# Optimization experiments

Hardware: AMD Instinct MI355X
Metric: run time of the kernel (lower is better)

## Reference

```python
"""Interleaved hybrid streaming-encoder trunk (4 layers).

Layer i uses token mixer (i mod 2): even layers run the Conformer convolution
module (pointwise + GLU -> causal depthwise conv, width 31 -> LayerNorm over
channels -> swish -> pointwise); odd layers run a causal multi-scale pooling
mixer (four channel groups, trailing mean over 2/4/8/16 positions minus the
token, per-group linear map, per-channel scale). Every layer is followed by a
dense squared-ReLU MLP. Pre-RMSNorm before each sub-layer, plain residual adds,
final RMSNorm.

Input : x (BATCH, SEQ, D_MODEL) float32 plus per-layer parameters.
Output: (BATCH, SEQ, D_MODEL).
"""
import jax, jax.numpy as jnp
from jax import lax

D_MODEL = 1024
BATCH = 8
SEQ = 2048
DEPTH = 4

N_MIXERS = 2
CONV_WIDTH = 31
POOL_WINDOWS = (2, 4, 8, 16)
N_POOL_GROUPS = len(POOL_WINDOWS)
GROUP_WIDTH = D_MODEL // N_POOL_GROUPS
D_FF = 4 * D_MODEL
N_CONV_LAYERS = (DEPTH + 1) // 2
N_POOL_LAYERS = DEPTH // 2
EPS = 1e-6


def rmsnorm(x, g):
    xf = x.astype(jnp.float32)
    y = xf * lax.rsqrt(jnp.mean(xf * xf, axis=-1, keepdims=True) + EPS)
    return (y * g.astype(jnp.float32)).astype(x.dtype)


def layernorm(x, g, b):
    xf = x.astype(jnp.float32)
    mu = jnp.mean(xf, axis=-1, keepdims=True)
    var = jnp.mean(jnp.square(xf - mu), axis=-1, keepdims=True)
    y = (xf - mu) * lax.rsqrt(var + EPS)
    return (y * g.astype(jnp.float32) + b.astype(jnp.float32)).astype(x.dtype)


def conformer_conv(h, w1, b1, w_dw, b_dw, ln_g, ln_b, w2, b2):
    u = jnp.einsum('bsd,de->bse', h, w1) + b1
    a, gate = jnp.split(u, 2, axis=-1)
    u = a * jax.nn.sigmoid(gate)
    u = lax.conv_general_dilated(
        u, w_dw[:, None, :].astype(u.dtype),
        window_strides=(1,), padding=[(CONV_WIDTH - 1, 0)],
        dimension_numbers=('NWC', 'WIO', 'NWC'),
        feature_group_count=D_MODEL) + b_dw
    u = jax.nn.silu(layernorm(u, ln_g, ln_b))
    return jnp.einsum('bsd,de->bse', u, w2) + b2


def pool_mixer(h, w_grp, b_grp, scale):
    S = h.shape[1]
    hf = h.astype(jnp.float32)
    cs = jnp.concatenate([jnp.zeros_like(hf[:, :1]), jnp.cumsum(hf, axis=1)], axis=1)
    pos = jnp.arange(S)
    outs = []
    for g, w in enumerate(POOL_WINDOWS):
        sl = slice(g * GROUP_WIDTH, (g + 1) * GROUP_WIDTH)
        lo = jnp.maximum(pos + 1 - w, 0)
        cnt = (pos + 1 - lo).astype(jnp.float32)[None, :, None]
        mean = (cs[:, pos + 1, sl] - cs[:, lo, sl]) / cnt
        outs.append(mean - hf[..., sl])
    p = jnp.concatenate(outs, axis=-1).astype(h.dtype)
    p = p.reshape(p.shape[0], S, N_POOL_GROUPS, GROUP_WIDTH)
    y = jnp.einsum('bsgc,gcd->bsgd', p, w_grp) + b_grp
    return y.reshape(h.shape) * scale


def sqrelu_mlp(h, w1, w2):
    u = jax.nn.relu(jnp.einsum('bsd,df->bsf', h, w1))
    return jnp.einsum('bsf,fd->bsd', u * u, w2)


def setup_inputs(seed: int = 0) -> dict:
    key = jax.random.key(seed)
    ks = jax.random.split(key, 20)
    f = jnp.float32
    D, F, NC, NP, G, GW = D_MODEL, D_FF, N_CONV_LAYERS, N_POOL_LAYERS, N_POOL_GROUPS, GROUP_WIDTH
    nrm = lambda k, s, sc: jax.random.normal(k, s, f) * sc
    return {
        "x": jax.random.normal(ks[0], (BATCH, SEQ, D), f),
        "norm_mix": 1.0 + nrm(ks[1], (DEPTH, D), 0.05),
        "norm_mlp": 1.0 + nrm(ks[2], (DEPTH, D), 0.05),
        "conv_w1": nrm(ks[3], (NC, D, 2 * D), D ** -0.5),
        "conv_b1": nrm(ks[4], (NC, 2 * D), 0.02),
        "conv_dw": nrm(ks[5], (NC, CONV_WIDTH, D), CONV_WIDTH ** -0.5),
        "conv_dwb": nrm(ks[6], (NC, D), 0.02),
        "conv_ln_g": 1.0 + nrm(ks[7], (NC, D), 0.05),
        "conv_ln_b": nrm(ks[8], (NC, D), 0.02),
        "conv_w2": nrm(ks[9], (NC, D, D), D ** -0.5),
        "conv_b2": nrm(ks[10], (NC, D), 0.02),
        "pool_w": nrm(ks[11], (NP, G, GW, GW), GW ** -0.5),
        "pool_b": nrm(ks[12], (NP, G, GW), 0.02),
        "pool_scale": 1.0 + nrm(ks[13], (NP, D), 0.1),
        "mlp_w1": nrm(ks[14], (DEPTH, D, F), D ** -0.5),
        "mlp_w2": nrm(ks[15], (DEPTH, F, D), F ** -0.5),
        "final_norm": 1.0 + nrm(ks[16], (D,), 0.05),
    }


def reference(x, norm_mix, norm_mlp, conv_w1, conv_b1, conv_dw, conv_dwb,
              conv_ln_g, conv_ln_b, conv_w2, conv_b2, pool_w, pool_b,
              pool_scale, mlp_w1, mlp_w2, final_norm):
    h = x
    ic, ip = 0, 0
    for i in range(DEPTH):
        hn = rmsnorm(h, norm_mix[i])
        if i % N_MIXERS == 0:
            mix = conformer_conv(hn, conv_w1[ic], conv_b1[ic], conv_dw[ic], conv_dwb[ic],
                                 conv_ln_g[ic], conv_ln_b[ic], conv_w2[ic], conv_b2[ic])
            ic += 1
        else:
            mix = pool_mixer(hn, pool_w[ip], pool_b[ip], pool_scale[ip])
            ip += 1
        h = h + mix
        h = h + sqrelu_mlp(rmsnorm(h, norm_mlp[i]), mlp_w1[i], mlp_w2[i])
    return rmsnorm(h, final_norm)
```

## Files before the change

kernel.hip:

```cpp
#include <hip/hip_runtime.h>
#include <cstdio>
#include <cstdint>
#include <type_traits>

#ifndef MK_PROBE
#define MK_PROBE 0
#endif
#ifndef MK_SHARE
#define MK_SHARE 0
#endif
#ifndef MK_EPI_DEPTH
#define MK_EPI_DEPTH 2
#endif
#ifndef MK_LDS2X
#define MK_LDS2X 0
#endif
#ifndef MK_EPI_OVL
#define MK_EPI_OVL 1
#endif
#ifndef MK_BAL
#define MK_BAL 1
#endif
#ifndef MK_PIPE
#define MK_PIPE 0
#endif
#ifndef MK_FUSE_POOL
#define MK_FUSE_POOL 1
#endif
#ifndef MK_PER_PHASE
#define MK_PER_PHASE 0
#endif

namespace pg8 {
#define PG8_LAS __attribute__((address_space(3)))
typedef unsigned short bf16_t;
typedef short bf16x8 __attribute__((ext_vector_type(8)));
typedef float f32x4 __attribute__((ext_vector_type(4)));
typedef unsigned u32x4 __attribute__((ext_vector_type(4)));
typedef unsigned u32x2 __attribute__((ext_vector_type(2)));
constexpr int BM = 256, BK = 64, HALF = 128, HTB = HALF * BK * 2  , STAGE_BYTES = 8 * HTB, NXCD = 8, WGM = 8;

__host__ __device__ __forceinline__ int lds_byte(int r, int c) { const int st = (r >> 4) * 2 + (c >> 5), rr = r & 15, cc = c & 31, ob = rr * 64 + cc * 2; return st * 1024 + (ob ^ (((ob >> 9) & 1) << 5)); }
__host__ __device__ __forceinline__ void stage_rc(int b, int& R, int& C) { const int st = b / 1024, sb = b % 1024, swz = sb ^ (((sb >> 9) & 1) << 5); R = (st >> 1) * 16 + swz / 64; C = (st & 1) * 32 + (swz % 64) / 2; }
__host__ __device__ __forceinline__ int perm32(int rho) { const int n = rho >> 4, i = rho & 15; return 8 * (i >> 2) + 4 * n + (i & 3); }

__device__ __forceinline__ int lane_now() { unsigned z = 0u; asm volatile("" : "+v"(z)); return (int)__builtin_amdgcn_mbcnt_hi(~0u, __builtin_amdgcn_mbcnt_lo(~0u, z)); }
struct Unit { int pm, pn; };
struct Gemm { const bf16_t* A; const bf16_t* Bt; int M, N, K; size_t a_pn_stride, a_bstride; };

struct StaticOrder {
    int nM, nN, nwg, G, c;
    __host__ __device__ void init(int M, int N, int G_, int c_) { nM = M / BM; nN = N / BM; nwg = nM * nN; G = G_; c = c_; }
    __host__ __device__ bool next(int i, Unit& u) const {
        const long L = (long)i * G + c; if (L >= nwg) return false;
        int wgid = (int)L; { const int q = nwg / NXCD, r = nwg % NXCD, xcd = wgid % NXCD, off = wgid / NXCD; wgid = (xcd < r ? xcd * (q + 1) : r * (q + 1) + (xcd - r) * q) + off; }
        const int nig = WGM * nN, gid = wgid / nig, fm = gid * WGM, gsz = (nM - fm) < WGM ? (nM - fm) : WGM;
        u.pm = fm + ((wgid % nig) % gsz); u.pn = (wgid % nig) / gsz; return true;
    }
    __device__ __forceinline__ void a_ready(const Unit&) const {}
    __device__ __forceinline__ void done(const Unit&) const {}
    static constexpr bool TWICE = false;
};
struct TwiceOrder : StaticOrder {
    __host__ __device__ bool next(int i, Unit& u) const { return StaticOrder::next(i >> 1, u); }
    static constexpr bool TWICE = true;
};

__device__ __forceinline__ unsigned cvt_pk_bf16(float lo, float hi) { unsigned r; asm volatile("v_cvt_pk_bf16_f32 %0, %1, %2" : "=v"(r) : "v"(lo), "v"(hi)); return r; }
constexpr float RMS_EPS = 1e-6f;

__device__ __forceinline__ void rows_rstd(const float* ss, int pm, PG8_LAS float* tab, int wr, int fr, int t, bool rebuild, float (&rs)[2][4]) {
    if (rebuild) {
        const int row = t >> 1, hf = t & 1;
        const f32x4* p = (const f32x4*)(ss + ((size_t)pm * BM + row) * 16 + 8 * hf);
        const f32x4 a = p[0], b = p[1]; float s = ((a[0] + a[1]) + (a[2] + a[3])) + ((b[0] + b[1]) + (b[2] + b[3]));
        s += __shfl_xor(s, 1);
        if (hf == 0) tab[row] = rsqrtf(s * (1.0f / 1024.0f) + RMS_EPS);
        asm volatile("s_waitcnt lgkmcnt(0)" ::: "memory"); __builtin_amdgcn_s_barrier(); asm volatile("" ::: "memory");
    }
#pragma unroll
    for (int ai = 0; ai < 2; ++ai)
#pragma unroll
        for (int m = 0; m < 4; ++m) rs[ai][m] = tab[ai * HALF + wr * 64 + m * 16 + fr];
}


struct EpiGlu {
    static constexpr bool PERM = true, AFTER_DRAIN = false;
    bf16_t* U; const float* bias; const float* ss; PG8_LAS float* tab;
    __device__ __forceinline__ void operator()(const f32x4 (&acc)[2][2][4][2], const Unit& u, int wr, int wc, int fr, int fq, int tid, int& tab_pm) const {
        const int row0 = u.pm * BM + wr * 64 + fr, col0 = u.pn * HALF + wc * 32 + 8 * fq;
        float rs[2][4]; rows_rstd(ss, u.pm, tab, wr, fr, tid, tab_pm != u.pm, rs); tab_pm = u.pm;
        f32x4 ba[2], bg[2];
#pragma unroll
        for (int n = 0; n < 2; ++n) { ba[n] = *(const f32x4*)(bias + col0 + 4 * n); bg[n] = *(const f32x4*)(bias + 1024 + col0 + 4 * n); }
#pragma unroll
        for (int ai = 0; ai < 2; ++ai)
#pragma unroll
            for (int m = 0; m < 4; ++m) { const float r = rs[ai][m]; float o[8];
#pragma unroll
                for (int n = 0; n < 2; ++n)
#pragma unroll
                    for (int i = 0; i < 4; ++i) { const float a = acc[ai][0][m][n][i] * r + ba[n][i], g = acc[ai][1][m][n][i] * r + bg[n][i];
                        o[4 * n + i] = a * __builtin_amdgcn_rcpf(1.0f + __builtin_amdgcn_exp2f(g * -1.44269504089f)); }
                u32x4 w; w.x = cvt_pk_bf16(o[0], o[1]); w.y = cvt_pk_bf16(o[2], o[3]); w.z = cvt_pk_bf16(o[4], o[5]); w.w = cvt_pk_bf16(o[6], o[7]);
                { const int row = row0 + ai * HALF + m * 16; *(u32x4*)(U + (size_t)(row >> 11) * (16u << 19) + (size_t)(row & 2047) * 1024 + col0) = w; } }
    }
};
struct EpiRelu2 {
    static constexpr bool PERM = true, AFTER_DRAIN = false;
    bf16_t* T; int ldc; const float* ss; PG8_LAS float* tab;
    __device__ __forceinline__ void operator()(const f32x4 (&acc)[2][2][4][2], const Unit& u, int wr, int wc, int fr, int fq, int tid, int& tab_pm) const {
        const int row0 = u.pm * BM + wr * 64 + fr, col0 = u.pn * BM + wc * 32 + 8 * fq;
        float rs[2][4]; rows_rstd(ss, u.pm, tab, wr, fr, tid, tab_pm != u.pm, rs); tab_pm = u.pm;
#pragma unroll
        for (int ai = 0; ai < 2; ++ai)
#pragma unroll
            for (int m = 0; m < 4; ++m) { const float r = rs[ai][m]; bf16_t* rowp = T + (size_t)(row0 + ai * HALF + m * 16) * ldc + col0;
#pragma unroll
                for (int bj = 0; bj < 2; ++bj) { f32x4 v0 = acc[ai][bj][m][0] * r, v1 = acc[ai][bj][m][1] * r;
#pragma unroll
                    for (int i = 0; i < 4; ++i) { v0[i] = fmaxf(v0[i], 0.f); v1[i] = fmaxf(v1[i], 0.f); }
                    v0 = v0 * v0; v1 = v1 * v1;
                    u32x4 w; w.x = cvt_pk_bf16(v0[0], v0[1]); w.y = cvt_pk_bf16(v0[2], v0[3]); w.z = cvt_pk_bf16(v1[0], v1[1]); w.w = cvt_pk_bf16(v1[2], v1[3]);
                    *(u32x4*)(rowp + bj * HALF) = w; } }
    }
};
struct EpiRes {
    static constexpr bool PERM = true, AFTER_DRAIN = false;
    bf16_t* hb; const float* bias; const float* bscale; float* ss; const bf16_t* hin;
    __device__ __forceinline__ void operator()(const f32x4 (&acc)[2][2][4][2], const Unit& u, int wr, int wc, int fr, int fq, int tid, int& tab_pm) const {
        const int row0 = u.pm * BM + wr * 64 + fr, col0 = u.pn * BM + wc * 32 + 8 * fq;
        f32x4 bv[2][2] = {{{0.f, 0.f, 0.f, 0.f}, {0.f, 0.f, 0.f, 0.f}}, {{0.f, 0.f, 0.f, 0.f}, {0.f, 0.f, 0.f, 0.f}}};
        if (bias) {
            const float* bs = bscale ? bscale : bias;
            f32x4 b[2][2], c[2][2];
#pragma unroll
            for (int bj = 0; bj < 2; ++bj)
#pragma unroll
                for (int n = 0; n < 2; ++n) { b[bj][n] = *(const f32x4*)(bias + col0 + bj * HALF + 4 * n); c[bj][n] = *(const f32x4*)(bs + col0 + bj * HALF + 4 * n); }
#pragma unroll
            for (int bj = 0; bj < 2; ++bj)
#pragma unroll
                for (int n = 0; n < 2; ++n) bv[bj][n] = bscale ? b[bj][n] * c[bj][n] : b[bj][n];
        }
        constexpr int DEPTH = MK_EPI_DEPTH;
        u32x4 pre[8][2];
#pragma unroll
        for (int g = 0; g < DEPTH; ++g)
#pragma unroll
            for (int bj = 0; bj < 2; ++bj) pre[g][bj] = *(const u32x4*)(hin + (size_t)(row0 + (g >> 2) * HALF + (g & 3) * 16) * 1024 + col0 + bj * HALF);
#pragma unroll
        for (int g = 0; g < 8; ++g) { const int ai = g >> 2, m = g & 3; const int row = row0 + ai * HALF + m * 16; const size_t off = (size_t)row * 1024 + col0; float q = 0.f;
            if (g + DEPTH < 8) {
#pragma unroll
                for (int bj = 0; bj < 2; ++bj) pre[g + DEPTH][bj] = *(const u32x4*)(hin + (size_t)(row0 + ((g + DEPTH) >> 2) * HALF + ((g + DEPTH) & 3) * 16) * 1024 + col0 + bj * HALF); }
#pragma unroll
            for (int bj = 0; bj < 2; ++bj) { const u32x4 o = pre[g][bj];
                f32x4 v0 = {__uint_as_float(o.x << 16), __uint_as_float(o.x & 0xffff0000u), __uint_as_float(o.y << 16), __uint_as_float(o.y & 0xffff0000u)};
                f32x4 v1 = {__uint_as_float(o.z << 16), __uint_as_float(o.z & 0xffff0000u), __uint_as_float(o.w << 16), __uint_as_float(o.w & 0xffff0000u)};
                v0 = v0 + acc[ai][bj][m][0] + bv[bj][0]; v1 = v1 + acc[ai][bj][m][1] + bv[bj][1];
                u32x4 w; w.x = cvt_pk_bf16(v0[0], v0[1]); w.y = cvt_pk_bf16(v0[2], v0[3]); w.z = cvt_pk_bf16(v1[0], v1[1]); w.w = cvt_pk_bf16(v1[2], v1[3]);
                *(u32x4*)(hb + off + bj * HALF) = w;
                q += (v0[0] * v0[0] + v0[1] * v0[1]) + (v0[2] * v0[2] + v0[3] * v0[3]) + (v1[0] * v1[0] + v1[1] * v1[1]) + (v1[2] * v1[2] + v1[3] * v1[3]); }
            q += __shfl_xor(q, 16); q += __shfl_xor(q, 32);
            if (fq == 0) ss[(size_t)row * 16 + u.pn * 4 + wc] = q; }
    }
};

template <class Epi, class Sched, bool ALIGN_EPI = false, bool SP2 = false>
__device__ __forceinline__ void gemm_phase(PG8_LAS unsigned char* lds, const Gemm g, const Sched& S, const Epi& E, const int tid) {
    const int wid = __builtin_amdgcn_readfirstlane(tid >> 6), lane = tid & 63, wr = wid >> 2, wc = wid & 3, fr = lane & 15, fq = lane >> 4;
    const int K = g.K, nt = K / BK;
    unsigned voffA[2], voffB[2];
#pragma unroll
    for (int i = 0; i < 2; ++i) { int R, C; stage_rc(tid * 16 + i * 8192, R, C); const int Rb = Epi::PERM ? ((R & ~31) + perm32(R & 31)) : R;
        voffA[i] = (unsigned)(R * K + C) * 2u; voffB[i] = (unsigned)(Rb * K + C) * 2u; }
    const unsigned kstep = (unsigned)(BK * 2), hstep = (unsigned)(HALF * K * 2), tstep = 2 * hstep;
    const unsigned pstep = (unsigned)(32 * K * 2);
    const __amdgpu_buffer_rsrc_t srdA = __builtin_amdgcn_make_buffer_rsrc((void*)g.A, (short)0, 0x7fffffff, 0x00020000), srdB = __builtin_amdgcn_make_buffer_rsrc((void*)g.Bt, (short)0, 0x7fffffff, 0x00020000);
    const unsigned ldsw = (unsigned)wid * 1024u;
    const int aoff = lds_byte(wr * 64 + fr, fq * 8), boff = lds_byte(wc * 32 + fr, fq * 8);
#define PG8_SA(b, h) (((b) * 2 + (h)) * HTB)
#define PG8_SB(b, h) ((4 + (b) * 2 + (h)) * HTB)
#define PG8_STAGE(bufoff, srd, soff, voff) do { _Pragma("unroll") for (int _i = 0; _i < 2; ++_i) \
        __builtin_amdgcn_raw_ptr_buffer_load_lds(srd, (PG8_LAS unsigned*)(lds + (bufoff) + ldsw + _i * 8192), 16, (voff)[_i], (soff), 0, 0); } while (0)
#define PG8_LDA1(dst, b, h) do { _Pragma("unroll") for (int m = 0; m < 4; ++m) _Pragma("unroll") for (int k = 0; k < 2; ++k) dst[m][k] = *(const PG8_LAS bf16x8*)(lds + PG8_SA(b, h) + aoff + m * 2048 + k * 1024); } while (0)
#if MK_LDS2X
#define PG8_LDA(dst, b, h) do { PG8_LDA1(dst, b, h); _Pragma("unroll") for (int m = 0; m < 4; ++m) _Pragma("unroll") for (int k = 0; k < 2; ++k) asm volatile("" : "+v"(dst[m][k])); asm volatile("" ::: "memory"); PG8_LDA1(dst, b, h); } while (0)
#else
#define PG8_LDA(dst, b, h) PG8_LDA1(dst, b, h)
#endif
#define PG8_LDB(dst, b, h) do { _Pragma("unroll") for (int n = 0; n < 2; ++n) _Pragma("unroll") for (int k = 0; k < 2; ++k) dst[n][k] = *(const PG8_LAS bf16x8*)(lds + PG8_SB(b, h) + boff + n * 2048 + k * 1024); } while (0)
#define PG8_MMA(ai, bj, At, Bt) do { __builtin_amdgcn_s_setprio(1); _Pragma("unroll") for (int m = 0; m < 4; ++m) _Pragma("unroll") for (int n = 0; n < 2; ++n) _Pragma("unroll") for (int k = 0; k < 2; ++k) \
        acc[ai][bj][m][n] = __builtin_amdgcn_mfma_f32_16x16x32_bf16(Bt[n][k], At[m][k], acc[ai][bj][m][n], 0, 0, 0); __builtin_amdgcn_s_setprio(0); } while (0)
#define PG8_WAIT_V(n) asm volatile("s_waitcnt vmcnt(" #n ")" ::: "memory")
#define PG8_WAIT_L(n) asm volatile("s_waitcnt lgkmcnt(" #n ")" ::: "memory")
#define PG8_BAR __builtin_amdgcn_s_barrier()
#define PG8_SCHED __builtin_amdgcn_sched_barrier(0)
    Unit cur, nxt; int ui = 0, tab_pm = -1;
    if (!S.next(0, cur)) return;
    f32x4 acc[2][2][4][2];
#pragma unroll
    for (int a = 0; a < 2; ++a)
#pragma unroll
        for (int b = 0; b < 2; ++b)
#pragma unroll
            for (int m = 0; m < 4; ++m)
#pragma unroll
                for (int n = 0; n < 2; ++n) acc[a][b][m][n] = (f32x4){0.f, 0.f, 0.f, 0.f};
    constexpr bool PIPE = SP2 && (MK_PIPE != 0);
    bf16x8 At[4][2], B0[2][2], B1[2][2]; bf16x8 Au[PIPE ? 4 : 1][2];
#define PG8_STAGE4(b, pa, pb) do { PG8_STAGE(PG8_SB(b, 0), srdB, (pb), voffB); PG8_STAGE(PG8_SB(b, 1), srdB, (pb) + hstep, voffB); PG8_STAGE(PG8_SA(b, 0), srdA, (pa), voffA); PG8_STAGE(PG8_SA(b, 1), srdA, (pa) + hstep, voffA); } while (0)
    unsigned cA = (unsigned)(cur.pm >> 3) * (unsigned)g.a_bstride + (unsigned)(cur.pm & 7) * tstep + (unsigned)cur.pn * (unsigned)g.a_pn_stride, cB = (unsigned)cur.pn * tstep;
    S.a_ready(cur);
    if constexpr (PIPE) {
        PG8_STAGE4(0, cA, cB); PG8_STAGE4(1, cA + kstep, cB + kstep);
        PG8_WAIT_V(8); PG8_BAR;
    } else if constexpr (SP2) {
        PG8_STAGE(PG8_SB(0, 0), srdB, cB, voffB); PG8_STAGE(PG8_SB(0, 1), srdB, cB + hstep, voffB); PG8_STAGE(PG8_SA(0, 0), srdA, cA, voffA); PG8_STAGE(PG8_SA(0, 1), srdA, cA + hstep, voffA);
        if (wr == 1) PG8_BAR;
        PG8_WAIT_V(2); PG8_BAR;
        if constexpr (MK_BAL != 0) { PG8_STAGE(PG8_SB(1, 0), srdB, cB + kstep, voffB); PG8_STAGE(PG8_SB(1, 1), srdB, cB + hstep + kstep, voffB); PG8_WAIT_V(4); PG8_BAR; }
        else {
        PG8_STAGE(PG8_SB(1, 0), srdB, cB + kstep, voffB); PG8_STAGE(PG8_SA(1, 0), srdA, cA + kstep, voffA); PG8_STAGE(PG8_SB(1, 1), srdB, cB + hstep + kstep, voffB);
        PG8_WAIT_V(6); PG8_BAR; }
    } else {
        PG8_STAGE(PG8_SB(0, 0), srdB, cB, voffB); PG8_STAGE(PG8_SA(0, 0), srdA, cA, voffA); PG8_STAGE(PG8_SB(0, 1), srdB, cB + hstep, voffB); PG8_STAGE(PG8_SA(0, 1), srdA, cA + hstep, voffA);
        if (wr == 1) PG8_BAR;
        PG8_WAIT_V(4); PG8_BAR;
        PG8_STAGE(PG8_SB(1, 0), srdB, cB + kstep, voffB); PG8_STAGE(PG8_SA(1, 0), srdA, cA + kstep, voffA); PG8_STAGE(PG8_SB(1, 1), srdB, cB + hstep + kstep, voffB);
        PG8_WAIT_V(6); PG8_BAR;
    }
    for (;;) {
        const bool has_next = S.next(ui + 1, nxt);
        const unsigned nA = has_next ? (unsigned)(nxt.pm >> 3) * (unsigned)g.a_bstride + (unsigned)(nxt.pm & 7) * tstep + (unsigned)nxt.pn * (unsigned)g.a_pn_stride : cA, nB = has_next ? (unsigned)nxt.pn * tstep : cB;
        if constexpr (PIPE) { PG8_LDA(At, 0, 0); PG8_LDB(B0, 0, 0); PG8_LDB(B1, 0, 1); PG8_SCHED; }
#pragma clang loop unroll(disable)
        for (int t = 0; t < nt; t += 2) {
            const bool last = (t == nt - 2);
            const unsigned a1 = cA + (unsigned)(t + 1) * kstep;
            const unsigned a2 = last ? nA : cA + (unsigned)(t + 2) * kstep, b2 = last ? nB : cB + (unsigned)(t + 2) * kstep;
            const unsigned a3 = a2 + kstep, b3 = b2 + kstep;
            if (last && has_next) S.a_ready(nxt);
            if constexpr (PIPE) {
#define PG8_KT(b, pa, pb, rn) do { \
            PG8_LDA(Au, b, 1); PG8_SCHED; \
            PG8_MMA(0, 0, At, B0); PG8_SCHED; \
            PG8_WAIT_L(0); PG8_WAIT_V(0); PG8_BAR; PG8_SCHED; \
            if (wr == 0) { PG8_STAGE(PG8_SB(b, 0), srdB, (pb), voffB); PG8_STAGE(PG8_SB(b, 1), srdB, (pb) + hstep, voffB); } PG8_SCHED; \
            PG8_MMA(0, 1, At, B1); PG8_SCHED; \
            if (rn) PG8_LDA(At, (b) ^ 1, 0); \
            if (wr == 0) { PG8_STAGE(PG8_SA(b, 0), srdA, (pa), voffA); PG8_STAGE(PG8_SA(b, 1), srdA, (pa) + hstep, voffA); } else { PG8_STAGE(PG8_SB(b, 0), srdB, (pb), voffB); PG8_STAGE(PG8_SB(b, 1), srdB, (pb) + hstep, voffB); } PG8_SCHED; \
            PG8_MMA(1, 0, Au, B0); PG8_SCHED; \
            if (rn) PG8_LDB(B0, (b) ^ 1, 0); \
            if (wr == 1) { PG8_STAGE(PG8_SA(b, 0), srdA, (pa), voffA); PG8_STAGE(PG8_SA(b, 1), srdA, (pa) + hstep, voffA); } PG8_SCHED; \
            PG8_MMA(1, 1, Au, B1); PG8_SCHED; \
            if (rn) PG8_LDB(B1, (b) ^ 1, 1); PG8_SCHED; } while (0)
            PG8_KT(0, a2, b2, true);
            PG8_KT(1, a3, b3, !last);
#undef PG8_KT
            } else if constexpr (SP2 && MK_BAL != 0) {
            PG8_LDB(B0, 0, 0); PG8_LDB(B1, 0, 1); PG8_SCHED; PG8_LDA(At, 0, 0); PG8_STAGE(PG8_SA(1, 0), srdA, a1, voffA); PG8_STAGE(PG8_SA(1, 1), srdA, a1 + hstep, voffA);
            PG8_WAIT_V(8); PG8_WAIT_L(0); PG8_BAR; PG8_MMA(0, 0, At, B0); PG8_MMA(0, 1, At, B1); PG8_BAR; PG8_SCHED;
            PG8_LDA(At, 0, 1); PG8_STAGE(PG8_SB(0, 0), srdB, b2, voffB); PG8_STAGE(PG8_SB(0, 1), srdB, b2 + hstep, voffB);
            PG8_WAIT_V(6); PG8_WAIT_L(0); PG8_BAR; PG8_MMA(1, 0, At, B0); PG8_MMA(1, 1, At, B1); PG8_BAR; PG8_SCHED;
            PG8_LDB(B0, 1, 0); PG8_LDB(B1, 1, 1); PG8_SCHED; PG8_LDA(At, 1, 0); PG8_STAGE(PG8_SA(0, 0), srdA, a2, voffA); PG8_STAGE(PG8_SA(0, 1), srdA, a2 + hstep, voffA);
            PG8_WAIT_V(8); PG8_WAIT_L(0); PG8_BAR; PG8_MMA(0, 0, At, B0); PG8_MMA(0, 1, At, B1); PG8_BAR; PG8_SCHED;
            PG8_LDA(At, 1, 1); PG8_STAGE(PG8_SB(1, 0), srdB, b3, voffB); PG8_STAGE(PG8_SB(1, 1), srdB, b3 + hstep, voffB);
            PG8_WAIT_V(6); PG8_WAIT_L(0); PG8_BAR; PG8_MMA(1, 0, At, B0); PG8_MMA(1, 1, At, B1); PG8_BAR; PG8_SCHED;
            } else if constexpr (SP2) {
            const bool landed = MK_EPI_OVL && t == 0 && ui > 0;
            PG8_LDB(B0, 0, 0); PG8_LDB(B1, 0, 1); PG8_SCHED; PG8_LDA(At, 0, 0); PG8_STAGE(PG8_SA(1, 1), srdA, a1 + hstep, voffA);
            if (!landed) PG8_WAIT_V(8); PG8_WAIT_L(0); PG8_BAR; PG8_MMA(0, 0, At, B0); PG8_MMA(0, 1, At, B1); PG8_BAR; PG8_SCHED;
            PG8_LDA(At, 0, 1); PG8_STAGE(PG8_SB(0, 0), srdB, b2, voffB); PG8_STAGE(PG8_SB(0, 1), srdB, b2 + hstep, voffB); PG8_STAGE(PG8_SA(0, 0), srdA, a2, voffA);
            if (!landed) PG8_WAIT_V(8); PG8_WAIT_L(0); PG8_BAR; PG8_MMA(1, 0, At, B0); PG8_MMA(1, 1, At, B1); PG8_BAR; PG8_SCHED;
            PG8_LDB(B0, 1, 0); PG8_LDB(B1, 1, 1); PG8_SCHED; PG8_LDA(At, 1, 0); PG8_STAGE(PG8_SA(0, 1), srdA, a2 + hstep, voffA);
            if (!landed) PG8_WAIT_V(8); PG8_WAIT_L(0); PG8_BAR; PG8_MMA(0, 0, At, B0); PG8_MMA(0, 1, At, B1); PG8_BAR; PG8_SCHED;
            PG8_LDA(At, 1, 1); PG8_STAGE(PG8_SB(1, 0), srdB, b3, voffB); PG8_STAGE(PG8_SB(1, 1), srdB, b3 + hstep, voffB); PG8_STAGE(PG8_SA(1, 0), srdA, a3, voffA);
            PG8_WAIT_V(8); PG8_WAIT_L(0); PG8_BAR; PG8_MMA(1, 0, At, B0); PG8_MMA(1, 1, At, B1); PG8_BAR; PG8_SCHED;
            } else {
            PG8_LDB(B0, 0, 0); PG8_SCHED; PG8_LDA(At, 0, 0); PG8_STAGE(PG8_SA(1, 1), srdA, a1 + hstep, voffA);
            PG8_WAIT_L(8); PG8_BAR; PG8_WAIT_L(0); PG8_MMA(0, 0, At, B0); PG8_BAR; PG8_SCHED;
            PG8_LDB(B1, 0, 1); PG8_STAGE(PG8_SB(0, 0), srdB, b2, voffB);
            PG8_BAR; PG8_WAIT_L(0); PG8_MMA(0, 1, At, B1); PG8_BAR;
            PG8_LDA(At, 0, 1); PG8_STAGE(PG8_SA(0, 0), srdA, a2, voffA);
            PG8_BAR; PG8_WAIT_L(0); PG8_MMA(1, 0, At, B0); PG8_BAR; PG8_SCHED;
            PG8_STAGE(PG8_SB(0, 1), srdB, b2 + hstep, voffB);
            PG8_WAIT_V(6); PG8_BAR; PG8_MMA(1, 1, At, B1); PG8_BAR;
            PG8_LDB(B0, 1, 0); PG8_SCHED; PG8_LDA(At, 1, 0); PG8_STAGE(PG8_SA(0, 1), srdA, a2 + hstep, voffA);
            PG8_WAIT_L(8); PG8_BAR; PG8_WAIT_L(0); PG8_MMA(0, 0, At, B0); PG8_BAR; PG8_SCHED;
            PG8_LDB(B1, 1, 1); PG8_STAGE(PG8_SB(1, 0), srdB, b3, voffB);
            PG8_BAR; PG8_WAIT_L(0); PG8_MMA(0, 1, At, B1); PG8_BAR;
            PG8_LDA(At, 1, 1); PG8_STAGE(PG8_SA(1, 0), srdA, a3, voffA);
            PG8_BAR; PG8_WAIT_L(0); PG8_MMA(1, 0, At, B0); PG8_BAR; PG8_SCHED;
            PG8_STAGE(PG8_SB(1, 1), srdB, b3 + hstep, voffB);
            PG8_WAIT_V(6); PG8_BAR; PG8_MMA(1, 1, At, B1); PG8_BAR;
            }
        }
        if constexpr (ALIGN_EPI && !PIPE) { if (wr == 0) PG8_BAR; }
        if constexpr (SP2 && !PIPE && MK_EPI_OVL && MK_BAL == 0) { if (has_next) PG8_WAIT_V(0); }
        if constexpr (!Epi::AFTER_DRAIN) { if (!Sched::TWICE || (ui & 1)) { const int le = lane_now(); E(acc, cur, wr, wc, le & 15, le >> 4, wid * 64 + le, tab_pm); S.done(cur); } }
        if (!has_next) break;
#pragma unroll
        for (int a = 0; a < 2; ++a)
#pragma unroll
            for (int b = 0; b < 2; ++b)
#pragma unroll
                for (int m = 0; m < 4; ++m)
#pragma unroll
                    for (int n = 0; n < 2; ++n) acc[a][b][m][n] = (f32x4){0.f, 0.f, 0.f, 0.f};
        cur = nxt; cA = nA; cB = nB; ++ui;
        if constexpr (ALIGN_EPI && !PIPE) { if (wr == 1) PG8_BAR; }
    }
    PG8_WAIT_V(0);
    if constexpr (!ALIGN_EPI && !PIPE) { if (wr == 0) PG8_BAR; }
    PG8_BAR;
#undef PG8_SA
#undef PG8_SB
#undef PG8_STAGE
#undef PG8_STAGE4
#undef PG8_LDA
#undef PG8_LDA1
#undef PG8_LDB
#undef PG8_MMA
#undef PG8_WAIT_V
#undef PG8_WAIT_L
#undef PG8_BAR
#undef PG8_SCHED
}

struct PoolSrc { const bf16_t* hb; const float* ss; };
__device__ __forceinline__ void pool_issue(unsigned (&x)[31], const __amdgpu_buffer_rsrc_t srd, unsigned soff, unsigned loff, bool above_zero) {
#pragma unroll
    for (int i = 0; i < 31; ++i) { unsigned v = __builtin_amdgcn_raw_buffer_load_b32(srd, (int)loff, (int)(soff + (unsigned)i * 2048u), 0); if (i < 15 && above_zero) v = 0u; x[i] = v; }
}
template <int W> __device__ __forceinline__ void pool_finish(const unsigned (&x)[31], const PG8_LAS float* tabr, PG8_LAS unsigned char* alo, PG8_LAS unsigned char* ahi, int R0, unsigned azv) {
    asm volatile("" : "+v"(azv)); const bool az = azv != 0u;
    typedef float f32x2 __attribute__((ext_vector_type(2)));
    const PG8_LAS float* tr = tabr + 16 + R0 - (W - 1);
#define PGF_HN(i) ((f32x2){__uint_as_float(x[16 - W + (i)] << 16), __uint_as_float(x[16 - W + (i)] & 0xffff0000u)} * tr[(i)])
    f32x2 win[W];
    f32x2 S = {0.f, 0.f};
#pragma unroll
    for (int i = 0; i < W; ++i) { win[i] = PGF_HN(i); S += win[i]; }
#pragma unroll
    for (int r = 0; r < 16; ++r) { const float inv = (r + 1 < W && az) ? 1.0f / (float)(r + 1) : 1.0f / (float)W;
        const f32x2 p = S * inv - win[(W - 1 + r) % W];
        *(PG8_LAS unsigned*)((r < 8 ? alo : ahi) + (r & 7) * 64) = cvt_pk_bf16(p.x, p.y);
        if (r < 15) { const f32x2 nw = PGF_HN(W + r); S += nw - win[r % W]; win[r % W] = nw; } }
#undef PGF_HN
}
template <class Epi, class Sched>
__device__ __forceinline__ void pool_gemm_phase(PG8_LAS unsigned char* lds, const bf16_t* Bt, const PoolSrc ps, const Sched& S, const Epi& E, const int tid) {
    const int wid = __builtin_amdgcn_readfirstlane(tid >> 6), lane = tid & 63, wr = wid >> 2, wc = wid & 3, fr = lane & 15, fq = lane >> 4;
    constexpr int K = 256;
    unsigned voffB[2];
#pragma unroll
    for (int i = 0; i < 2; ++i) { int R, C; stage_rc(tid * 16 + i * 8192, R, C); const int Rb = (R & ~31) + perm32(R & 31); voffB[i] = (unsigned)(Rb * K + C) * 2u; }
    const unsigned kstep = (unsigned)(BK * 2), hstep = (unsigned)(HALF * K * 2), tstep = 2 * hstep;
    const unsigned ldsw = (unsigned)wid * 1024u;
    const int aoff = lds_byte(wr * 64 + fr, fq * 8), boff = lds_byte(wc * 32 + fr, fq * 8);
    PG8_LAS float* const tabr = (PG8_LAS float*)(lds + STAGE_BYTES + 2048);
#define PGF_SA(b, h) (((b) * 2 + (h)) * HTB)
#define PGF_SB(b, h) ((4 + (b) * 2 + (h)) * HTB)
#define PGF_STAGE(bufoff, soff) do { _Pragma("unroll") for (int _i = 0; _i < 2; ++_i) \
        __builtin_amdgcn_raw_ptr_buffer_load_lds(srdB, (PG8_LAS unsigned*)(lds + (bufoff) + ldsw + _i * 8192), 16, voffB[_i], (soff), 0, 0); } while (0)
    const __amdgpu_buffer_rsrc_t srdB = __builtin_amdgcn_make_buffer_rsrc((void*)Bt, (short)0, 0x7fffffff, 0x00020000);
    const __amdgpu_buffer_rsrc_t srdH = __builtin_amdgcn_make_buffer_rsrc((void*)(ps.hb - 16 * 1024), (short)0, 0x7fffffff, 0x00020000);
    const int cp = tid & 31, R0 = (tid >> 5) * 16;
    const int stA = ((R0 >> 4) & 7) * 2 + (cp >> 4), hA = R0 >> 7, cb = (cp & 15) * 4;
    Unit cur; f32x4 acc[2][2][4][2]; bf16x8 At[4][2], B0[2][2]; int tab_pm = -1;
#pragma unroll 1
    for (int ui = 0; S.next(ui, cur); ++ui) {
        const int g = cur.pn, P = cur.pm, sq = (P & 7) * 256; const bool zero_above = (P & 7) == 0;
        int tq = tid; asm volatile("" : "+v"(tq));
        const bool trow = tq < 272 && !(tq < 16 && zero_above);
        f32x4 p0 = {0.f, 0.f, 0.f, 0.f}, p1 = p0, p2 = p0, p3 = p0;
        if (trow) { const f32x4* p = (const f32x4*)(ps.ss + (size_t)(P * BM + tq - 16) * 16); p0 = p[0]; p1 = p[1]; p2 = p[2]; p3 = p[3]; }
        __builtin_amdgcn_sched_barrier(0);
        const unsigned cB = (unsigned)g * tstep;
        PGF_STAGE(PGF_SB(0, 0), cB); PGF_STAGE(PGF_SB(0, 1), cB + hstep);
        const unsigned ub0 = (unsigned)((P * BM + 1) * 2048 + g * 512);
        const unsigned loff = (unsigned)(R0 * 2048 + 4 * cp); const bool above_zero = zero_above && R0 == 0; const unsigned azv = above_zero ? 1u : 0u;
        unsigned x[31];
        pool_issue(x, srdH, ub0, loff, above_zero);
        __builtin_amdgcn_sched_barrier(0);
        if (tq < 272) { float r = 0.f;
            if (trow) { const float t = ((p0[0] + p0[1]) + (p0[2] + p0[3])) + ((p1[0] + p1[1]) + (p1[2] + p1[3])) + ((p2[0] + p2[1]) + (p2[2] + p2[3])) + ((p3[0] + p3[1]) + (p3[2] + p3[3]));
                r = rsqrtf(t * (1.0f / 1024.0f) + RMS_EPS); }
            tabr[tq] = r; }
        asm volatile("s_waitcnt lgkmcnt(0)" ::: "memory"); __builtin_amdgcn_s_barrier(); asm volatile("" ::: "memory");
#define PGF_FIN(bb) do { PG8_LAS unsigned char* ab = lds + PGF_SA((bb), hA) + stA * 1024; \
          PG8_LAS unsigned char* alo = ab + cb, * ahi = ab + 512 + (cb ^ 32);                        \
          if (g == 0) pool_finish<2>(x, tabr, alo, ahi, R0, azv); else if (g == 1) pool_finish<4>(x, tabr, alo, ahi, R0, azv); else if (g == 2) pool_finish<8>(x, tabr, alo, ahi, R0, azv); else pool_finish<16>(x, tabr, alo, ahi, R0, azv); } while (0)
#define PGF_MMA(bb) do { _Pragma("unroll") for (int ai = 0; ai < 2; ++ai) { \
                _Pragma("unroll") for (int m = 0; m < 4; ++m) _Pragma("unroll") for (int k = 0; k < 2; ++k) At[m][k] = *(const PG8_LAS bf16x8*)(lds + PGF_SA((bb), ai) + aoff + m * 2048 + k * 1024); \
                _Pragma("unroll") for (int bj = 0; bj < 2; ++bj) { \
                    _Pragma("unroll") for (int n = 0; n < 2; ++n) _Pragma("unroll") for (int k = 0; k < 2; ++k) B0[n][k] = *(const PG8_LAS bf16x8*)(lds + PGF_SB((bb), bj) + boff + n * 2048 + k * 1024); \
                    __builtin_amdgcn_s_setprio(1); \
                    _Pragma("unroll") for (int m = 0; m < 4; ++m) _Pragma("unroll") for (int n = 0; n < 2; ++n) _Pragma("unroll") for (int k = 0; k < 2; ++k) \
                        acc[ai][bj][m][n] = __builtin_amdgcn_mfma_f32_16x16x32_bf16(B0[n][k], At[m][k], acc[ai][bj][m][n], 0, 0, 0); \
                    __builtin_amdgcn_s_setprio(0); } } } while (0)
        PGF_FIN(0);
        if (wr == 1) pool_issue(x, srdH, ub0 + 128u, loff, above_zero);
        __builtin_amdgcn_sched_barrier(0);
#pragma unroll
        for (int a = 0; a < 2; ++a)
#pragma unroll
            for (int b = 0; b < 2; ++b)
#pragma unroll
                for (int m = 0; m < 4; ++m)
#pragma unroll
                    for (int n = 0; n < 2; ++n) acc[a][b][m][n] = (f32x4){0.f, 0.f, 0.f, 0.f};
#pragma unroll 1
        for (int kt = 0; kt < 4; ++kt) { const int b = kt & 1;
            asm volatile("s_waitcnt lgkmcnt(0)" ::: "memory"); if (wr == 0 || kt == 3) asm volatile("s_waitcnt vmcnt(0)" ::: "memory"); else asm volatile("s_waitcnt vmcnt(31)" ::: "memory");
            __builtin_amdgcn_s_barrier(); asm volatile("" ::: "memory");
            if (kt < 3) { PGF_STAGE(PGF_SB(b ^ 1, 0), cB + (unsigned)(kt + 1) * kstep); PGF_STAGE(PGF_SB(b ^ 1, 1), cB + hstep + (unsigned)(kt + 1) * kstep); }
            if (wr == 1 && kt < 3) PGF_FIN(b ^ 1);
            if (kt + wr < 3) pool_issue(x, srdH, ub0 + 128u * (unsigned)(kt + 1 + wr), loff, above_zero);
            __builtin_amdgcn_sched_barrier(0);
            PGF_MMA(b);
            __builtin_amdgcn_sched_barrier(0);
            if (wr == 0 && kt < 3) PGF_FIN(b ^ 1);
        }
#undef PGF_FIN
#undef PGF_MMA
        { const int le = lane_now(); E(acc, cur, wr, wc, le & 15, le >> 4, wid * 64 + le, tab_pm); }
        asm volatile("s_waitcnt vmcnt(0) lgkmcnt(0)" ::: "memory"); __builtin_amdgcn_s_barrier(); asm volatile("" ::: "memory");
    }
#undef PGF_SA
#undef PGF_SB
#undef PGF_STAGE
}
}

constexpr int NWAVES = 8;
constexpr int BATCH = 8, SEQ = 2048, D = 1024, FF = 4096, DEPTH = 4, CW = 31, NG = 4, GW = 256;
constexpr int M = BATCH * SEQ;
constexpr float LN_EPS = 1e-6f;

constexpr size_t MiB = 1u << 20;
constexpr size_t WS_CTL = 0, CTL_ZERO_BYTES = 64 * 1024;
constexpr size_t WS_SS = 1 * MiB;
constexpr size_t WS_WC1 = 10 * MiB;
constexpr size_t WS_WC2 = 18 * MiB;
constexpr size_t WS_WP = 22 * MiB;
constexpr size_t WS_WM1 = 23 * MiB;
constexpr size_t WS_WM2 = 55 * MiB;
constexpr size_t WS_HB = 87 * MiB;
constexpr size_t WS_T = 119 * MiB;
constexpr size_t SLAB = 16 * MiB;
constexpr size_t WS_U = WS_T, WS_V = WS_T + 4 * MiB, WS_P = WS_T + 8 * MiB;
constexpr size_t WS_END = 247 * MiB;
constexpr size_t OUT_HB2 = 64 * 1024;
constexpr int CW_BAR = 1024;

constexpr int RING_OFF = 0, RING_BYTES = 131072;
constexpr int LDSCTL_OFF = RING_BYTES, MISC_OFF = LDSCTL_OFF + 320;
constexpr int LDS_BYTES = 147456;

#define GAS __attribute__((address_space(1)))
#define LAS __attribute__((address_space(3)))
typedef unsigned short bf16;
typedef unsigned v4u __attribute__((ext_vector_type(4)));
typedef unsigned v2u __attribute__((ext_vector_type(2)));
typedef float f32x4 __attribute__((ext_vector_type(4)));
typedef GAS unsigned gu32;
#define RLX_AGENT __ATOMIC_RELAXED, __HIP_MEMORY_SCOPE_AGENT
#define LDS_WAIT() asm volatile("s_waitcnt lgkmcnt(0)" ::: "memory")
#define VM_WAIT() asm volatile("s_waitcnt vmcnt(0)" ::: "memory")
__device__ __forceinline__ unsigned pk2(float lo, float hi) { return pg8::cvt_pk_bf16(lo, hi); }
__device__ __forceinline__ float bflo(unsigned u) { return __uint_as_float(u << 16); }
__device__ __forceinline__ float bfhi(unsigned u) { return __uint_as_float(u & 0xffff0000u); }

#define XB_TMO      128
#define XB_XCNT(j)  (256  + 64 * (j))
#define XB_XSUB(j)  (1280 + 64 * (j))
#define XB_XGEN(j)  (2304 + 64 * (j))
#define XB_TOP      3328
#define XB_TOPGEN   3392
#define XCD_BAR_WORDS 3456
#define XB_SPIN_CAP (1u << 18)
__device__ __forceinline__ unsigned xb_ld(unsigned* p)              { return __hip_atomic_load(p, __ATOMIC_RELAXED, __HIP_MEMORY_SCOPE_AGENT); }
__device__ __forceinline__ unsigned xb_add(unsigned* p, unsigned v) { return __hip_atomic_fetch_add(p, v, __ATOMIC_RELAXED, __HIP_MEMORY_SCOPE_AGENT); }
__device__ __forceinline__ unsigned xb_xcc_id() { return (unsigned)__builtin_amdgcn_s_getreg((3 << 11) | 20) & 0xFu; }
#define XB_SPIN(cond, bar) do { unsigned _sp = 0; while (cond) { __builtin_amdgcn_s_sleep(1); \
    if ((++_sp & 255u) == 0u) { if (xb_ld(&(bar)[XB_TMO])) break; if (_sp > XB_SPIN_CAP) { atomicAdd(&(bar)[XB_TMO], 1u); break; } } } } while (0)
struct XcdBarrier { unsigned* bar; unsigned x; volatile LAS unsigned* st; };
__device__ __forceinline__ XcdBarrier xcd_barrier_post(unsigned* bar, volatile LAS unsigned* st) {
    XcdBarrier b; b.bar = bar; b.x = xb_xcc_id(); b.st = st;
    if (threadIdx.x == 0) (void)xb_add(&bar[XB_XCNT(b.x)], 1u);
    return b;
}
__device__ __forceinline__ void xcd_barrier_complete(unsigned* bar, unsigned x, unsigned& nloc, unsigned& nx) {
    const unsigned G = gridDim.x * gridDim.y * gridDim.z;
    unsigned sum, cnt, mine, sp = 0u;
    for (;;) {
        sum = 0u; cnt = 0u; mine = 0u;
#pragma unroll
        for (unsigned j = 0; j < 16; ++j) { const unsigned c = xb_ld(&bar[XB_XCNT(j)]); sum += c; cnt += (c > 0u) ? 1u : 0u; mine = (j == x) ? c : mine; }
        if (sum == G) break;
        __builtin_amdgcn_s_sleep(1);
        if ((++sp & 255u) == 0u) { if (xb_ld(&bar[XB_TMO])) break; if (sp > XB_SPIN_CAP) { atomicAdd(&bar[XB_TMO], 1u); break; } }
    }
    nloc = mine > 0u ? mine : 1u; nx = cnt > 0u ? cnt : 1u;
}
__device__ __forceinline__ void xcd_barrier(const XcdBarrier& b, bool t0) {
    asm volatile("s_waitcnt vmcnt(0)" ::: "memory");
    __syncthreads();
    if (t0) {
        unsigned* bar = b.bar;
        __builtin_amdgcn_s_waitcnt(0);
        unsigned nloc = b.st[0], nx = b.st[1];
        if (nloc == 0u) { xcd_barrier_complete(bar, b.x, nloc, nx); b.st[0] = nloc; b.st[1] = nx; }
        const unsigned old = xb_add(&bar[XB_XSUB(b.x)], 1u);
        const unsigned gen = old / nloc;
        if (old + 1u == (gen + 1u) * nloc) {
            __builtin_amdgcn_fence(__ATOMIC_RELEASE, "agent");
            asm volatile("s_waitcnt vmcnt(0)" ::: "memory");
            const unsigned og = xb_add(&bar[XB_TOP], 1u);
            const unsigned tg = og / nx;
            if (og + 1u == (tg + 1u) * nx) xb_add(&bar[XB_TOPGEN], 1u);
            else XB_SPIN(xb_ld(&bar[XB_TOPGEN]) == tg, bar);
            __builtin_amdgcn_fence(__ATOMIC_ACQUIRE, "agent");
            xb_add(&bar[XB_XGEN(b.x)], 1u);
            asm volatile("s_waitcnt vmcnt(0)" ::: "memory");
        } else {
            XB_SPIN(xb_ld(&bar[XB_XGEN(b.x)]) == gen, bar);
            __builtin_amdgcn_fence(__ATOMIC_ACQUIRE, "agent");
            asm volatile("s_waitcnt vmcnt(0)" ::: "memory");
        }
    }
    __syncthreads();
}

constexpr int CW_XCC = 8192;
constexpr int CW_GRP = 8192 + 512;
constexpr int CW_GTMO = 8192 + 512 + 64 * 8;
__device__ __forceinline__ void group_barrier(unsigned* ctl, int gx, int ng, bool same_xcd, bool t0) {
    asm volatile("s_waitcnt vmcnt(0)" ::: "memory");
    __syncthreads();
    if (t0) {
        if (!same_xcd) { __builtin_amdgcn_fence(__ATOMIC_RELEASE, "agent"); }
        asm volatile("s_waitcnt vmcnt(0)" ::: "memory");
        unsigned* cnt = ctl + CW_GRP + 64 * gx;
        const unsigned old = xb_add(cnt, 1u);
        const unsigned target = (old / (unsigned)ng + 1u) * (unsigned)ng;
        unsigned sp = 0u;
        while (xb_ld(cnt) < target) { __builtin_amdgcn_s_sleep(1);
            if ((++sp & 255u) == 0u) { if (xb_ld(ctl + CW_GTMO)) break; if (sp > XB_SPIN_CAP) { atomicAdd(ctl + CW_GTMO, 1u); break; } } }
        __builtin_amdgcn_fence(__ATOMIC_ACQUIRE, "agent");
        asm volatile("s_waitcnt vmcnt(0)" ::: "memory");
    }
    __syncthreads();
}

struct Args { const float* in[17]; float* out; unsigned char* ws; int ph_lo, ph_hi; };
typedef const __attribute__((address_space(4))) Args CArgs;
struct Frame {
    LAS unsigned char* lds;
    int tid, lane, wave, vcu, G;
    int gx, gj, ng, grouped;
};
__device__ __forceinline__ float wave_sum(float v) {
#pragma unroll
    for (int o = 1; o < 64; o <<= 1) v += __shfl_xor(v, o);
    return v;
}

struct P0Job { const float* W; const float* gk; const float* sn; bf16* WT; int ldw, K, drow0; };
__device__ __forceinline__ P0Job p0_decode(CArgs* ap, int it) {
    constexpr int I_C1 = 16 * 64, I_C2 = 16 * 32, I_P = 4 * 8, I_M1 = 16 * 128, I_M2 = 64 * 32;
    constexpr int E_C1 = 2 * I_C1, E_C2 = E_C1 + 2 * I_C2, E_P = E_C2 + 8 * I_P, E_M1 = E_P + 4 * I_M1;
    unsigned char* ws = ap->ws; P0Job j; j.gk = nullptr; j.sn = nullptr;
    if (it < E_C1) { const int l = it / I_C1, r = it % I_C1, kb = r / 64, nb = r % 64, n0 = 32 * nb, k0 = 64 * kb;
        const int bj = n0 >> 10, rem = n0 & 1023; j.drow0 = 256 * (rem >> 7) + 128 * bj + (rem & 127); j.ldw = 2 * D; j.K = D;
        j.W = ap->in[3] + (size_t)l * D * 2 * D + (size_t)k0 * (2 * D) + n0; j.gk = ap->in[1] + (2 * l) * D + k0; j.WT = (bf16*)(ws + WS_WC1) + (size_t)l * 2 * D * D + k0; }
    else if (it < E_C2) { const int q = it - E_C1, l = q / I_C2, r = q % I_C2, k0 = 64 * (r / 32), n0 = 32 * (r % 32); j.drow0 = n0; j.ldw = D; j.K = D;
        j.W = ap->in[9] + (size_t)l * D * D + (size_t)k0 * D + n0; j.WT = (bf16*)(ws + WS_WC2) + (size_t)l * D * D + k0; }
    else if (it < E_P) { const int q = it - E_C2, lg = q / I_P, l = lg >> 2, g = lg & 3, r = q % I_P, k0 = 64 * (r / 8), n0 = 32 * (r % 8); j.drow0 = g * GW + n0; j.ldw = GW; j.K = GW;
        j.W = ap->in[11] + (size_t)lg * GW * GW + (size_t)k0 * GW + n0; j.gk = ap->in[1] + (2 * l + 1) * D + g * GW + k0; j.sn = ap->in[13] + l * D + g * GW + n0; j.WT = (bf16*)(ws + WS_WP) + (size_t)l * D * GW + k0; }
    else if (it < E_M1) { const int q = it - E_P, l = q / I_M1, r = q % I_M1, k0 = 64 * (r / 128), n0 = 32 * (r % 128); j.drow0 = n0; j.ldw = FF; j.K = D;
        j.W = ap->in[14] + (size_t)l * D * FF + (size_t)k0 * FF + n0; j.gk = ap->in[2] + l * D + k0; j.WT = (bf16*)(ws + WS_WM1) + (size_t)l * D * FF + k0; }
    else { const int q = it - E_M1, l = q / I_M2, r = q % I_M2, k0 = 64 * (r / 32), n0 = 32 * (r % 32); j.drow0 = n0; j.ldw = D; j.K = FF;
        j.W = ap->in[15] + (size_t)l * D * FF + (size_t)k0 * D + n0; j.WT = (bf16*)(ws + WS_WM2) + (size_t)l * D * FF + k0; }
    return j;
}
__device__ __forceinline__ void p0_load(const P0Job& j, float (&v)[32], int lane) {
    const float* p = j.W + (size_t)(lane >> 5) * j.ldw + (lane & 31);
#pragma unroll
    for (int i = 0; i < 32; ++i) v[i] = p[(size_t)(2 * i) * j.ldw];
}
__device__ __forceinline__ void p0_finish(const P0Job& j, const float (&v)[32], LAS float* scr, int lane) {
#pragma unroll
    for (int i = 0; i < 32; ++i) scr[(2 * i + (lane >> 5)) * 33 + (lane & 31)] = v[i];
    const int c = lane & 7;
    f32x4 g0 = {1.f, 1.f, 1.f, 1.f}, g1 = g0;
    if (j.gk) { g0 = *(const f32x4*)(j.gk + 8 * c); g1 = *(const f32x4*)(j.gk + 8 * c + 4); }
    LDS_WAIT(); asm volatile("" ::: "memory");
#pragma unroll
    for (int jj = 0; jj < 4; ++jj) { const int n = (lane >> 3) + 8 * jj; const LAS float* s = scr + (8 * c) * 33 + n; const float sc = j.sn ? j.sn[n] : 1.0f;
        v4u o; o.x = pk2(s[0 * 33] * g0.x * sc, s[1 * 33] * g0.y * sc); o.y = pk2(s[2 * 33] * g0.z * sc, s[3 * 33] * g0.w * sc); o.z = pk2(s[4 * 33] * g1.x * sc, s[5 * 33] * g1.y * sc); o.w = pk2(s[6 * 33] * g1.z * sc, s[7 * 33] * g1.w * sc);
        *(GAS v4u*)(j.WT + (size_t)(j.drow0 + n) * j.K + 8 * c) = o; }
    LDS_WAIT(); asm volatile("" ::: "memory");
}
constexpr int P0_NITEMS = 2 * 16 * 64 + 2 * 16 * 32 + 8 * 4 * 8 + 4 * 16 * 128 + 4 * 64 * 32, P0_FIRST = 16 * 64;
__device__ __forceinline__ void p0_items(const Frame& F, CArgs* ap, int first, int last, int st) {
    LAS float* scr = (LAS float*)(F.lds + RING_OFF + F.wave * 16384);
    if (first < last) {
        float vc[32], vn[32];
        P0Job job = p0_decode(ap, first); p0_load(job, vc, F.lane);
        for (int it = first; it < last; it += st) {
            const int itn = (it + st < last) ? it + st : it;
            const P0Job jobn = p0_decode(ap, itn); p0_load(jobn, vn, F.lane);
            __builtin_amdgcn_sched_barrier(0);
            p0_finish(job, vc, scr, F.lane);
            job = jobn;
#pragma unroll
            for (int i = 0; i < 32; ++i) vc[i] = vn[i];
        }
    }
}
__device__ __forceinline__ void p0a_phase(const Frame& F, CArgs* ap) {
    const int gw = F.vcu * NWAVES + F.wave, NGW = F.G * NWAVES;
    { const float* x = ap->in[0]; bf16* hb = (bf16*)(ap->ws + WS_HB); float* ss0 = (float*)(ap->ws + WS_SS);
      const int mb = F.grouped ? SEQ * F.gx : 0, ms = F.grouped ? 2 * (F.gj * NWAVES + F.wave) : 2 * gw, mst = F.grouped ? 2 * F.ng * NWAVES : 2 * NGW, mc = F.grouped ? SEQ : M;
      for (int ml = ms; ml < mc; ml += mst) { const int m = mb + ml;
        const GAS f32x4* xr = (const GAS f32x4*)(x + (size_t)m * D) + F.lane;
        f32x4 v[8];
#pragma unroll
        for (int j = 0; j < 8; ++j) v[j] = xr[64 * j];
        float s0 = 0.f, s1 = 0.f;
#pragma unroll
        for (int j = 0; j < 4; ++j) { s0 += (v[j].x * v[j].x + v[j].y * v[j].y) + (v[j].z * v[j].z + v[j].w * v[j].w); s1 += (v[4 + j].x * v[4 + j].x + v[4 + j].y * v[4 + j].y) + (v[4 + j].z * v[4 + j].z + v[4 + j].w * v[4 + j].w); }
        s0 = wave_sum(s0); s1 = wave_sum(s1);
        GAS v2u* o8 = (GAS v2u*)(hb + (size_t)m * D) + F.lane;
#pragma unroll
        for (int j = 0; j < 8; ++j) { v2u w; w.x = pk2(v[j].x, v[j].y); w.y = pk2(v[j].z, v[j].w); o8[64 * j] = w; }
        if (F.lane < 32) ss0[(size_t)m * 16 + F.lane] = (F.lane == 0) ? s0 : (F.lane == 16 ? s1 : 0.f);
      } }
    p0_items(F, ap, gw, P0_FIRST, NGW);
}
constexpr int CW_WDONE = 8192 + 512 + 64 * 9;
__device__ __forceinline__ void p0b_phase(const Frame& F, CArgs* ap) {
    constexpr int NB = P0_NITEMS - P0_FIRST;
    if (F.grouped) {
#if MK_SHARE == 0
        const int c0 = F.gx * F.gx, c1 = (F.gx + 1) * (F.gx + 1), ct = 64;
#elif MK_SHARE == 1
        const int c0 = F.gx * (F.gx - 1) / 2, c1 = F.gx * (F.gx + 1) / 2, ct = 28;
#elif MK_SHARE == 2
        const int c0 = (F.gx - 1) * F.gx * (2 * F.gx - 1) / 6, c1 = F.gx * (F.gx + 1) * (2 * F.gx + 1) / 6, ct = 140;
#else
        const int c0 = F.gx * F.gx + 2 * F.gx, c1 = (F.gx + 1) * (F.gx + 1) + 2 * (F.gx + 1), ct = 80;
#endif
        const int i0 = P0_FIRST + (int)(((long)NB * c0) / ct), i1 = P0_FIRST + (int)(((long)NB * c1) / ct);
        p0_items(F, ap, i0 + F.gj * NWAVES + F.wave, i1, F.ng * NWAVES); }
    else p0_items(F, ap, P0_FIRST + F.vcu * NWAVES + F.wave, P0_NITEMS, F.G * NWAVES);
    VM_WAIT(); __syncthreads();
    if (F.tid == 0) { __builtin_amdgcn_fence(__ATOMIC_RELEASE, "agent"); asm volatile("s_waitcnt vmcnt(0)" ::: "memory"); xb_add((unsigned*)(ap->ws + WS_CTL) + CW_WDONE, 1u); }
}
__device__ __forceinline__ void wait_weights(unsigned* ctl, volatile LAS unsigned* wst, unsigned G, bool t0) {
    if (wst[0] == 0u) {
        if (t0) { unsigned sp = 0u;
            while (xb_ld(ctl + CW_WDONE) < G) { __builtin_amdgcn_s_sleep(2); if ((++sp & 255u) == 0u) { if (xb_ld(ctl + CW_GTMO)) break; if (sp > XB_SPIN_CAP) { atomicAdd(ctl + CW_GTMO, 1u); break; } } }
            __builtin_amdgcn_fence(__ATOMIC_ACQUIRE, "agent"); asm volatile("s_waitcnt vmcnt(0)" ::: "memory");
            wst[0] = 1u; }
        __syncthreads();
    }
}

__device__ __forceinline__ float wave_reduce32(float (&v)[32], int lane) {
#define WR_STEP(NN, BIT) { const bool hi = (lane & (BIT)) != 0; _Pragma("unroll") for (int i = 0; i < (NN); ++i) { const float send = hi ? v[i] : v[i + (NN)], keep = hi ? v[i + (NN)] : v[i]; v[i] = keep + __shfl_xor(send, (BIT)); } }
    WR_STEP(16, 32) WR_STEP(8, 16) WR_STEP(4, 8) WR_STEP(2, 4) WR_STEP(1, 2)
#undef WR_STEP
    return v[0] + __shfl_xor(v[0], 1);
}
typedef float f32x2 __attribute__((ext_vector_type(2)));
constexpr int CR = 8, CWIN = CR + CW - 1;
template <int SKIP> __device__ __forceinline__ void conv_fma(const unsigned (&xr)[CWIN], const f32x2 (&w)[CW], f32x2 (&acc)[CR]) {
#pragma unroll
    for (int i = SKIP; i < CWIN; ++i) {
        const f32x2 xv = {bflo(xr[i]), bfhi(xr[i])};
#pragma unroll
        for (int r = 0; r < CR; ++r) { const int j = i - r; if (j >= 0 && j < CW) acc[r] += xv * w[j]; }
    }
}
__device__ __forceinline__ float wave_reduce16(float (&v)[16], int lane) {
#define WR_STEP(NN, BIT) { const bool hi = (lane & (BIT)) != 0; _Pragma("unroll") for (int i = 0; i < (NN); ++i) { const float send = hi ? v[i] : v[i + (NN)], keep = hi ? v[i + (NN)] : v[i]; v[i] = keep + __shfl_xor(send, (BIT)); } }
    WR_STEP(8, 32) WR_STEP(4, 16) WR_STEP(2, 8) WR_STEP(1, 4)
#undef WR_STEP
    float t = v[0] + __shfl_xor(v[0], 2); return t + __shfl_xor(t, 1);
}
__device__ __forceinline__ void conv_phase(const Frame& F, CArgs* ap, int l) {
    const bf16* U = (const bf16*)(ap->ws + WS_U); bf16* V = (bf16*)(ap->ws + WS_V);
    const int ch = 128 * F.wave + 2 * F.lane;
    const float* wdw = ap->in[5] + (size_t)l * CW * D + ch;
    const f32x2 bdw = *(const f32x2*)(ap->in[6] + l * D + ch), lg = *(const f32x2*)(ap->in[7] + l * D + ch), lb = *(const f32x2*)(ap->in[8] + l * D + ch);
    LAS float* red = (LAS float*)(F.lds + RING_OFF);
    int par = 0;
    constexpr int NIT = M / 64, IPS = SEQ / 64, NCH = 64 / CR;
    const unsigned voff = (unsigned)ch * 2u;
    const int ib = F.grouped ? IPS * F.gx : 0, is = F.grouped ? F.gj : F.vcu, ist = F.grouped ? F.ng : F.G, ic = F.grouped ? IPS : NIT;
    for (int il = is; il < ic; il += ist) { const int item = ib + il;
        const int sq = (item % IPS) * 64;
        const char* ub = (const char*)U + (size_t)(item / IPS) * SLAB + ((ptrdiff_t)sq - (CW - 1)) * (D * 2);
        unsigned xc[CWIN], xn[CR];
#pragma unroll
        for (int i = 0; i < CWIN; ++i) xc[i] = *(const unsigned*)(ub + (ptrdiff_t)i * (D * 2) + voff);
        f32x2 w[CW];
#pragma unroll
        for (int j = 0; j < CW; ++j) w[j] = *(const f32x2*)(wdw + (size_t)j * D);
#pragma unroll 1
        for (int c = 0; c < NCH; ++c) {
            const int cn = c < NCH - 1 ? c + 1 : NCH - 1;
#pragma unroll
            for (int i = 0; i < CR; ++i) xn[i] = *(const unsigned*)(ub + (ptrdiff_t)(CR * cn + CW - 1 + i) * (D * 2) + voff);
            __builtin_amdgcn_sched_barrier(0);
            f32x2 acc[CR];
#pragma unroll
            for (int r = 0; r < CR; ++r) acc[r] = bdw;
            const int s0 = sq + CR * c;
            if (s0 >= 32) conv_fma<0>(xc, w, acc);
            else if (s0 == 24) conv_fma<6>(xc, w, acc);
            else if (s0 == 16) conv_fma<14>(xc, w, acc);
            else if (s0 == 8) conv_fma<22>(xc, w, acc);
            else conv_fma<30>(xc, w, acc);
            float v[2 * CR];
#pragma unroll
            for (int r = 0; r < CR; ++r) { const f32x2 cc = acc[r]; v[2 * r] = cc.x + cc.y; v[2 * r + 1] = cc.x * cc.x + cc.y * cc.y; }
            const float tot = wave_reduce16(v, F.lane);
            LAS float* redp = red + (par ? 256 : 0); par ^= 1;
            if ((F.lane & 3) == 0) redp[((F.lane >> 3) * 8 + F.wave) * 2 + ((F.lane >> 2) & 1)] = tot;
            __syncthreads();
            float mean_l, rstd_l;
            { const LAS f32x4* pr = (const LAS f32x4*)(redp + (F.lane & 7) * 16);
              const f32x4 p0 = pr[0], p1 = pr[1], p2 = pr[2], p3 = pr[3];
              mean_l = (((p0.x + p0.z) + (p1.x + p1.z)) + ((p2.x + p2.z) + (p3.x + p3.z))) * (1.0f / D);
              const float ex2 = (((p0.y + p0.w) + (p1.y + p1.w)) + ((p2.y + p2.w) + (p3.y + p3.w))) * (1.0f / D);
              rstd_l = rsqrtf(fmaxf(ex2 - mean_l * mean_l, 0.f) + LN_EPS); }
            bf16* vb = V + (size_t)(item / IPS) * (SLAB / 2) + ((size_t)sq + CR * c) * D + ch;
#pragma unroll
            for (int r = 0; r < CR; ++r) {
                const float mean = __uint_as_float(__builtin_amdgcn_readlane(__float_as_uint(mean_l), r)), rstd = __uint_as_float(__builtin_amdgcn_readlane(__float_as_uint(rstd_l), r));
                f32x2 y = (acc[r] - mean) * (lg * rstd) + lb;
#pragma unroll
                for (int i = 0; i < 2; ++i) y[i] = y[i] * __builtin_amdgcn_rcpf(1.0f + __builtin_amdgcn_exp2f(y[i] * -1.44269504089f));
                *(unsigned*)(vb + (size_t)r * D) = pk2(y.x, y.y);
            }
#pragma unroll
            for (int i = 0; i < CW - 1; ++i) xc[i] = xc[i + CR];
#pragma unroll
            for (int i = 0; i < CR; ++i) xc[CW - 1 + i] = xn[i];
        }
    }
}

constexpr int PR = 8;
template <int W> __device__ __forceinline__ void pool_item(const bf16* hb, const float* ss, bf16* P, int b, int g, int s0, int lane) {
    constexpr int NR = PR + W - 1;
    const bf16* hp = hb + (size_t)b * SEQ * D + g * GW + 4 * lane;
    v2u hr[NR];
#pragma unroll
    for (int i = 0; i < NR; ++i) { const int s = s0 - (W - 1) + i, sc = s < 0 ? 0 : s; hr[i] = *(const v2u*)(hp + (size_t)sc * D); }
    float rs;
    { const int s = s0 - (W - 1) + lane, sc = s < 0 ? 0 : (s >= SEQ ? SEQ - 1 : s); const f32x4* p = (const f32x4*)(ss + ((size_t)b * SEQ + sc) * 16);
      const f32x4 p0 = p[0], p1 = p[1], p2 = p[2], p3 = p[3];
      const float t = ((p0.x + p0.y) + (p0.z + p0.w)) + ((p1.x + p1.y) + (p1.z + p1.w)) + ((p2.x + p2.y) + (p2.z + p2.w)) + ((p3.x + p3.y) + (p3.z + p3.w));
      rs = rsqrtf(t * (1.0f / D) + pg8::RMS_EPS); }
    f32x4 hn[NR];
#pragma unroll
    for (int i = 0; i < NR; ++i) { const int s = s0 - (W - 1) + i; const float r = (s < 0) ? 0.f : __shfl(rs, i); const f32x4 hv = {bflo(hr[i].x), bfhi(hr[i].x), bflo(hr[i].y), bfhi(hr[i].y)}; hn[i] = hv * r; }
    bf16* pp = P + (size_t)b * (SLAB / 2) + ((size_t)g * SEQ + s0) * GW + 4 * lane;
#pragma unroll
    for (int r = 0; r < PR; ++r) { f32x4 sum = hn[r];
#pragma unroll
        for (int j = 1; j < W; ++j) sum += hn[r + j];
        const int s = s0 + r; const float inv = 1.0f / (float)((s + 1) < W ? (s + 1) : W);
        const f32x4 p = sum * inv - hn[r + W - 1];
        v2u o; o.x = pk2(p.x, p.y); o.y = pk2(p.z, p.w); *(v2u*)(pp + (size_t)r * GW) = o; }
}
__device__ __forceinline__ void pool_phase(const Frame& F, CArgs* ap, const float* ss) {
    const bf16* hf = (const bf16*)(ap->ws + WS_HB); bf16* P = (bf16*)(ap->ws + WS_P);
    const int gw = F.vcu * NWAVES + F.wave, NGW = F.G * NWAVES;
    constexpr int PIB = NG * (SEQ / PR);
    const int ib = F.grouped ? PIB * F.gx : 0, is = F.grouped ? F.gj * NWAVES + F.wave : gw, ist = F.grouped ? F.ng * NWAVES : NGW, ic = F.grouped ? PIB : BATCH * PIB;
    for (int il = is; il < ic; il += ist) { const int it = ib + il;
        const int g = it & 3, q = it >> 2, b = q / (SEQ / PR), s0 = (q % (SEQ / PR)) * PR;
        if (g == 0) pool_item<2>(hf, ss, P, b, 0, s0, F.lane);
        else if (g == 1) pool_item<4>(hf, ss, P, b, 1, s0, F.lane);
        else if (g == 2) pool_item<8>(hf, ss, P, b, 2, s0, F.lane);
        else pool_item<16>(hf, ss, P, b, 3, s0, F.lane);
    }
}

__device__ __forceinline__ void final_phase(const Frame& F, CArgs* ap, const float* ss) {
    const int gw = F.vcu * NWAVES + F.wave, NGW = F.G * NWAVES;
    const float* fn = ap->in[16]; float* out = ap->out; const bf16* hb = (const bf16*)(ap->ws + WS_HB);
    f32x4 gn[4];
#pragma unroll
    for (int j = 0; j < 4; ++j) gn[j] = *(const f32x4*)(fn + 4 * F.lane + 256 * j);
    const int mb = F.grouped ? SEQ * F.gx : 0, ms = F.grouped ? 2 * (F.gj * NWAVES + F.wave) : 2 * gw, mst = F.grouped ? 2 * F.ng * NWAVES : 2 * NGW, mc = F.grouped ? SEQ : M;
    for (int ml = ms; ml < mc; ml += mst) { const int m = mb + ml;
        float t = ss[(size_t)m * 16 + (F.lane & 31)];
        const GAS v2u* hr = (const GAS v2u*)(hb + (size_t)m * D) + F.lane;
        v2u raw[8];
#pragma unroll
        for (int j = 0; j < 8; ++j) raw[j] = hr[64 * j];
        t += __shfl_xor(t, 1); t += __shfl_xor(t, 2); t += __shfl_xor(t, 4); t += __shfl_xor(t, 8);
        const float rs0 = rsqrtf(__shfl(t, 0) * (1.0f / D) + pg8::RMS_EPS), rs1 = rsqrtf(__shfl(t, 16) * (1.0f / D) + pg8::RMS_EPS);
        GAS f32x4* ho = (GAS f32x4*)(out + (size_t)m * D) + F.lane;
#pragma unroll
        for (int j = 0; j < 8; ++j) { const f32x4 hv = {bflo(raw[j].x), bfhi(raw[j].x), bflo(raw[j].y), bfhi(raw[j].y)}; ho[64 * j] = hv * (j < 4 ? rs0 : rs1) * gn[j & 3]; }
    }
}

constexpr int NPH = 21;
constexpr int TAB_OFF = LDSCTL_OFF + 1024;
__global__ void __launch_bounds__(NWAVES * 64, 2) enc_fwd(Args args) {
    extern __shared__ __attribute__((aligned(16))) unsigned char lds[];
    LAS unsigned char* const ldsb = (LAS unsigned char*)lds;
    CArgs* ap = (CArgs*)__builtin_amdgcn_kernarg_segment_ptr();
    for (int u = threadIdx.x; u < (LDS_BYTES - LDSCTL_OFF) / 4; u += NWAVES * 64) ((LAS unsigned*)(ldsb + LDSCTL_OFF))[u] = 0u;
    __syncthreads();
#if !MK_PER_PHASE
    const XcdBarrier bar = xcd_barrier_post((unsigned*)(ap->ws + WS_CTL) + CW_BAR, (volatile LAS unsigned*)(ldsb + MISC_OFF) + 8);
    if (threadIdx.x == 0 && gridDim.x <= 256) __hip_atomic_store((unsigned*)(ap->ws + WS_CTL) + CW_XCC + blockIdx.x, bar.x + 1u, __ATOMIC_RELAXED, __HIP_MEMORY_SCOPE_AGENT);
    volatile LAS unsigned* const gst = (volatile LAS unsigned*)(ldsb + MISC_OFF) + 16;
#endif
    PG8_LAS float* const tab = (PG8_LAS float*)(ldsb + TAB_OFF);
    const int wave_s = __builtin_amdgcn_readfirstlane((int)threadIdx.x >> 6);
    const int ph_hi = ap->ph_hi;
    for (int ph = ap->ph_lo; ph < ph_hi; ++ph) {
      int nrep = 1;
      if (MK_PROBE) { const int r_ = (ph - 2) % 9; const bool mid = ph > 1 && ph < NPH - 1;
          if (((MK_PROBE & 1) && ph <= 1) || (mid && (((MK_PROBE & 2) && r_ == 0) || ((MK_PROBE & 4) && r_ == 1) || ((MK_PROBE & 8) && (r_ == 3 || r_ == 7)) || ((MK_PROBE & 16) && r_ == (MK_FUSE_POOL ? 6 : 5))))) nrep = 2; }
      for (int rep = 0; rep < nrep; ++rep) {
        asm volatile("" : "+s"(ap));
        int bid = blockIdx.x, G = gridDim.x;
        asm volatile("" : "+s"(bid), "+s"(G));
        Frame F; F.lds = ldsb; F.tid = 0; F.lane = 0; F.wave = wave_s; F.G = G;
#define MKF() do { F.lane = pg8::lane_now(); F.tid = wave_s * 64 + F.lane; } while (0)
        F.vcu = (G % 8 == 0) ? (bid % 8) * (G / 8) + bid / 8 : bid;
        F.grouped = (G == 256); F.gx = bid % 8; F.gj = bid / 8; F.ng = G / 8;
        unsigned char* const ws = ap->ws; float* const SS = (float*)(ws + WS_SS);
        volatile LAS unsigned* const wst = (volatile LAS unsigned*)(ldsb + MISC_OFF) + 20;
        if (ph >= 4) wait_weights((unsigned*)(ws + WS_CTL), wst, (unsigned)G, wave_s * 64 + pg8::lane_now() == 0);
        if (ph == 0) {
#ifndef NO_P0
            asm volatile("; MARK P0 begin"); MKF(); p0a_phase(F, ap); asm volatile("; MARK P0 end");
#endif
        }
        else if (ph == 1) {
#ifndef NO_P0
            MKF(); p0b_phase(F, ap);
#endif
        }
        else if (ph == NPH - 1) {
#ifndef NO_FINAL
            asm volatile("; MARK FINAL begin"); MKF(); final_phase(F, ap, SS + (size_t)8 * M * 16); asm volatile("; MARK FINAL end");
#endif
        }
        else {
            const int q = ph - 2, lp = q / 9, r = q % 9, i = 2 * lp + (r >= 5 ? 1 : 0);
            bf16* const hbA = (bf16*)(ws + WS_HB); bf16* const hbB = (bf16*)((unsigned char*)ap->out + OUT_HB2);
            bf16* const hbc = (MK_FUSE_POOL && ((lp == 0 && r >= 7) || (lp == 1 && r <= 4))) ? hbB : hbA;
            const int kin = (r == 0 || r == 5) ? 2 * i : 2 * i + 1;
            if (r == 0) {
                pg8::Gemm g{hbc, (const bf16*)(ws + WS_WC1) + (size_t)lp * 2 * D * D, M, 2 * D, D, 0, (size_t)SEQ * D * 2}; pg8::StaticOrder S; S.init(M, 2 * D, G, bid);
                pg8::EpiGlu E{(bf16*)(ws + WS_U), ap->in[4] + lp * 2 * D, SS + (size_t)kin * M * 16, tab};
#ifndef NO_G1
                asm volatile("; MARK G1 begin"); pg8::gemm_phase<pg8::EpiGlu, pg8::StaticOrder, true, true>(F.lds + RING_OFF, g, S, E, wave_s * 64 + pg8::lane_now()); asm volatile("; MARK G1 end");
#endif
            } else if (r == 1) {
#ifndef NO_CONV
                asm volatile("; MARK CONV begin"); MKF(); conv_phase(F, ap, lp); asm volatile("; MARK CONV end");
#endif
            }
            else if (r == 5) { if (!MK_FUSE_POOL) {
#ifndef NO_POOL
                asm volatile("; MARK POOL begin"); MKF(); pool_phase(F, ap, SS + (size_t)kin * M * 16); asm volatile("; MARK POOL end");
#endif
            } }
            else if (r == 3 || r == 7) {
                pg8::Gemm g{hbc, (const bf16*)(ws + WS_WM1) + (size_t)i * D * FF, M, FF, D, 0, (size_t)SEQ * D * 2}; typedef std::conditional<(MK_PROBE & 64) != 0, pg8::TwiceOrder, pg8::StaticOrder>::type Ord3; Ord3 S; S.init(M, FF, G, bid);
                pg8::EpiRelu2 E{(bf16*)(ws + WS_T), FF, SS + (size_t)kin * M * 16, tab};
#ifndef NO_G3
                asm volatile("; MARK G3 begin"); pg8::gemm_phase<pg8::EpiRelu2, Ord3, true, true>(F.lds + RING_OFF, g, S, E, wave_s * 64 + pg8::lane_now()); asm volatile("; MARK G3 end");
#endif
            } else {
                pg8::Gemm g; const float* mbias = nullptr; const float* mbscale = nullptr; int kout;
                if (r == 2) { g = pg8::Gemm{(const bf16*)(ws + WS_V), (const bf16*)(ws + WS_WC2) + (size_t)lp * D * D, M, D, D, 0, SLAB}; mbias = ap->in[10] + lp * D; kout = 2 * i + 1; }
                else if (r == 6) { g = pg8::Gemm{(const bf16*)(ws + WS_P), (const bf16*)(ws + WS_WP) + (size_t)lp * D * GW, M, D, GW, (size_t)SEQ * GW * 2, SLAB}; mbias = ap->in[12] + lp * D; mbscale = ap->in[13] + lp * D; kout = 2 * i + 1; }
                else { g = pg8::Gemm{(const bf16*)(ws + WS_T), (const bf16*)(ws + WS_WM2) + (size_t)i * D * FF, M, D, FF, 0, SLAB}; kout = 2 * i + 2; }
                typedef std::conditional<(MK_PROBE & 128) != 0, pg8::TwiceOrder, pg8::StaticOrder>::type Ord2; Ord2 S; S.init(M, D, G, bid);
                if (MK_FUSE_POOL && r == 6) {
                    pg8::StaticOrder Sp; Sp.init(M, D, G, bid);
                    bf16* const hin_ = (lp == 0) ? hbA : hbB; bf16* const hout_ = (lp == 0) ? hbB : hbA;
                    pg8::EpiRes Ep{hout_, mbias, mbscale, SS + (size_t)kout * M * 16, hin_};
                    const pg8::PoolSrc psrc{hin_, SS + (size_t)(2 * i) * M * 16};
                    pg8::pool_gemm_phase<pg8::EpiRes, pg8::StaticOrder>(F.lds + RING_OFF, (const bf16*)(ws + WS_WP) + (size_t)lp * D * GW, psrc, Sp, Ep, wave_s * 64 + pg8::lane_now());
                } else {
                pg8::EpiRes E{hbc, mbias, mbscale, SS + (size_t)kout * M * 16, hbc};
#ifndef NO_G2
                asm volatile("; MARK G2 begin"); pg8::gemm_phase<pg8::EpiRes, Ord2, true, true>(F.lds + RING_OFF, g, S, E, wave_s * 64 + pg8::lane_now()); asm volatile("; MARK G2 end");
#endif
                }
            }
        }
#if !MK_PER_PHASE
        const int tid = wave_s * 64 + pg8::lane_now();
        if (ph + 1 < ph_hi && !(MK_FUSE_POOL && ph > 1 && ph < NPH - 1 && (ph - 2) % 9 == 5)) {
            if (ph == 1 && F.grouped) { }
            else if (ph == 0 || !F.grouped || (MK_FUSE_POOL && ph == NPH - 2)) { xcd_barrier(bar, tid == 0); if (MK_PROBE & 32) xcd_barrier(bar, tid == 0); }
            else {
                unsigned* ctl = (unsigned*)(ap->ws + WS_CTL);
                if (gst[0] == 0u) {
                    if (tid == 0) { unsigned same = 1u;
                        for (int k = 0; k < F.ng; ++k) same &= (xb_ld(ctl + CW_XCC + F.gx + 8 * k) == bar.x + 1u) ? 1u : 0u;
                        gst[0] = same ? 1u : 2u; }
                    __syncthreads();
                }
                const bool same_xcd = gst[0] == 1u;
                group_barrier(ctl, F.gx, F.ng, same_xcd, tid == 0); if (MK_PROBE & 32) group_barrier(ctl, F.gx, F.ng, same_xcd, tid == 0);
            }
        }
#endif
#undef MKF
      }
    }
}

extern "C" void kernel_launch(void* const* d_in, const int* in_sizes, int n_in, void* d_out, int out_size, void* d_ws, size_t ws_size, hipStream_t stream) {
    static int grid = 0;
    if (grid == 0) {
        if (n_in != 17 || in_sizes[0] != M * D || out_size != M * D || ws_size < WS_END) { fprintf(stderr, "kernel_launch: unexpected shapes (n_in %d, in0 %d, out %d, ws %zu); nothing launched\n", n_in, n_in > 0 ? in_sizes[0] : -1, out_size, ws_size); grid = -1; return; }
        int dev = 0, cus = 0, per_cu = 0;
        if (hipGetDevice(&dev) != hipSuccess || hipDeviceGetAttribute(&cus, hipDeviceAttributeMultiprocessorCount, dev) != hipSuccess) { grid = -1; return; }
        if (hipFuncSetAttribute((const void*)enc_fwd, hipFuncAttributeMaxDynamicSharedMemorySize, LDS_BYTES) != hipSuccess) { fprintf(stderr, "kernel_launch: hipFuncSetAttribute failed\n"); grid = -1; return; }
        if (hipOccupancyMaxActiveBlocksPerMultiprocessor(&per_cu, (const void*)enc_fwd, NWAVES * 64, LDS_BYTES) != hipSuccess || per_cu < 1) { fprintf(stderr, "kernel_launch: occupancy query reports %d workgroups per CU\n", per_cu); }
        (void)hipGetLastError();
        grid = cus;
    }
    if (grid < 0) return;
    (void)hipMemsetAsync((char*)d_ws + WS_CTL, 0, CTL_ZERO_BYTES, stream);
    Args a{};
    for (int i = 0; i < 17; ++i) a.in[i] = (const float*)d_in[i];
    a.out = (float*)d_out; a.ws = (unsigned char*)d_ws;
#if MK_PER_PHASE
    for (int p = 0; p < NPH; ++p) { a.ph_lo = p; a.ph_hi = p + 1; hipLaunchKernelGGL(enc_fwd, dim3(grid), dim3(NWAVES * 64), LDS_BYTES, stream, a); }
#else
    a.ph_lo = 0; a.ph_hi = NPH;
    hipLaunchKernelGGL(enc_fwd, dim3(grid), dim3(NWAVES * 64), LDS_BYTES, stream, a);
#endif
}
```

Measured before the change: 1.264 ms.

## Split group barriers into arrive/wait seams, fuse final norm, lazy phase-0 sync

Splits the inter-workgroup group barrier into an arrive step after each phase and a deferred wait that runs inside the next phase, after weight or B-tile prefetch has been issued. The aim is to hide barrier latency behind loads. The change also fuses the final RMSNorm into the last GEMM epilogue through an in-epilogue XCD barrier, and replaces the phase-0 global barrier with a lazy weight-done counter. Smaller pieces: conv weights are hoisted out of the item loop, the wave reduction now uses permlane/DPP, spin sleep times change, and MK_SHARE is set to 3. The price is more intricate synchronization ordering and a higher risk of races.

```diff
diff --git a/kernel.hip b/kernel.hip
--- a/kernel.hip
+++ b/kernel.hip
@@ -7,7 +7,7 @@
 #define MK_PROBE 0
 #endif
 #ifndef MK_SHARE
-#define MK_SHARE 0
+#define MK_SHARE 3
 #endif
 #ifndef MK_EPI_DEPTH
 #define MK_EPI_DEPTH 2
@@ -17,6 +17,12 @@
 #endif
 #ifndef MK_EPI_OVL
 #define MK_EPI_OVL 1
+#endif
+#ifndef MK_FUSE_FINAL
+#define MK_FUSE_FINAL 1
+#endif
+#ifndef MK_LAZY0
+#define MK_LAZY0 1
 #endif
 #ifndef MK_BAL
 #define MK_BAL 1
@@ -168,8 +174,9 @@
     }
 };
 
-template <class Epi, class Sched, bool ALIGN_EPI = false, bool SP2 = false>
-__device__ __forceinline__ void gemm_phase(PG8_LAS unsigned char* lds, const Gemm g, const Sched& S, const Epi& E, const int tid) {
+struct NoSeam { __device__ __forceinline__ void operator()() const {} };
+template <class Epi, class Sched, bool ALIGN_EPI = false, bool SP2 = false, class Seam = NoSeam>
+__device__ __forceinline__ void gemm_phase(PG8_LAS unsigned char* lds, const Gemm g, const Sched& S, const Epi& E, const int tid, const Seam& W = Seam()) {
     const int wid = __builtin_amdgcn_readfirstlane(tid >> 6), lane = tid & 63, wr = wid >> 2, wc = wid & 3, fr = lane & 15, fq = lane >> 4;
     const int K = g.K, nt = K / BK;
     unsigned voffA[2], voffB[2];
@@ -214,15 +221,22 @@
 #define PG8_STAGE4(b, pa, pb) do { PG8_STAGE(PG8_SB(b, 0), srdB, (pb), voffB); PG8_STAGE(PG8_SB(b, 1), srdB, (pb) + hstep, voffB); PG8_STAGE(PG8_SA(b, 0), srdA, (pa), voffA); PG8_STAGE(PG8_SA(b, 1), srdA, (pa) + hstep, voffA); } while (0)
     unsigned cA = (unsigned)(cur.pm >> 3) * (unsigned)g.a_bstride + (unsigned)(cur.pm & 7) * tstep + (unsigned)cur.pn * (unsigned)g.a_pn_stride, cB = (unsigned)cur.pn * tstep;
     S.a_ready(cur);
+    if constexpr (!(SP2 && !PIPE && MK_BAL != 0)) W();
     if constexpr (PIPE) {
         PG8_STAGE4(0, cA, cB); PG8_STAGE4(1, cA + kstep, cB + kstep);
         PG8_WAIT_V(8); PG8_BAR;
+    } else if constexpr (SP2 && MK_BAL != 0) {
+        PG8_STAGE(PG8_SB(0, 0), srdB, cB, voffB); PG8_STAGE(PG8_SB(0, 1), srdB, cB + hstep, voffB); PG8_STAGE(PG8_SB(1, 0), srdB, cB + kstep, voffB); PG8_STAGE(PG8_SB(1, 1), srdB, cB + hstep + kstep, voffB);
+        W();
+        PG8_STAGE(PG8_SA(0, 0), srdA, cA, voffA); PG8_STAGE(PG8_SA(0, 1), srdA, cA + hstep, voffA);
+        if (wr == 1) PG8_BAR;
+        PG8_WAIT_V(2); PG8_BAR;
+        PG8_WAIT_V(0); PG8_BAR;
     } else if constexpr (SP2) {
         PG8_STAGE(PG8_SB(0, 0), srdB, cB, voffB); PG8_STAGE(PG8_SB(0, 1), srdB, cB + hstep, voffB); PG8_STAGE(PG8_SA(0, 0), srdA, cA, voffA); PG8_STAGE(PG8_SA(0, 1), srdA, cA + hstep, voffA);
         if (wr == 1) PG8_BAR;
         PG8_WAIT_V(2); PG8_BAR;
-        if constexpr (MK_BAL != 0) { PG8_STAGE(PG8_SB(1, 0), srdB, cB + kstep, voffB); PG8_STAGE(PG8_SB(1, 1), srdB, cB + hstep + kstep, voffB); PG8_WAIT_V(4); PG8_BAR; }
-        else {
+        {
         PG8_STAGE(PG8_SB(1, 0), srdB, cB + kstep, voffB); PG8_STAGE(PG8_SA(1, 0), srdA, cA + kstep, voffA); PG8_STAGE(PG8_SB(1, 1), srdB, cB + hstep + kstep, voffB);
         PG8_WAIT_V(6); PG8_BAR; }
     } else {
@@ -351,8 +365,8 @@
         if (r < 15) { const f32x2 nw = PGF_HN(W + r); S += nw - win[r % W]; win[r % W] = nw; } }
 #undef PGF_HN
 }
-template <class Epi, class Sched>
-__device__ __forceinline__ void pool_gemm_phase(PG8_LAS unsigned char* lds, const bf16_t* Bt, const PoolSrc ps, const Sched& S, const Epi& E, const int tid) {
+template <class Epi, class Sched, class Seam>
+__device__ __forceinline__ void pool_gemm_phase(PG8_LAS unsigned char* lds, const bf16_t* Bt, const PoolSrc ps, const Sched& S, const Epi& E, const int tid, const Seam& W) {
     const int wid = __builtin_amdgcn_readfirstlane(tid >> 6), lane = tid & 63, wr = wid >> 2, wc = wid & 3, fr = lane & 15, fq = lane >> 4;
     constexpr int K = 256;
     unsigned voffB[2];
@@ -374,13 +388,14 @@
 #pragma unroll 1
     for (int ui = 0; S.next(ui, cur); ++ui) {
         const int g = cur.pn, P = cur.pm, sq = (P & 7) * 256; const bool zero_above = (P & 7) == 0;
+        const unsigned cB = (unsigned)g * tstep;
+        PGF_STAGE(PGF_SB(0, 0), cB); PGF_STAGE(PGF_SB(0, 1), cB + hstep);
+        if (ui == 0) W();
         int tq = tid; asm volatile("" : "+v"(tq));
         const bool trow = tq < 272 && !(tq < 16 && zero_above);
         f32x4 p0 = {0.f, 0.f, 0.f, 0.f}, p1 = p0, p2 = p0, p3 = p0;
         if (trow) { const f32x4* p = (const f32x4*)(ps.ss + (size_t)(P * BM + tq - 16) * 16); p0 = p[0]; p1 = p[1]; p2 = p[2]; p3 = p[3]; }
         __builtin_amdgcn_sched_barrier(0);
-        const unsigned cB = (unsigned)g * tstep;
-        PGF_STAGE(PGF_SB(0, 0), cB); PGF_STAGE(PGF_SB(0, 1), cB + hstep);
         const unsigned ub0 = (unsigned)((P * BM + 1) * 2048 + g * 512);
         const unsigned loff = (unsigned)(R0 * 2048 + 4 * cp); const bool above_zero = zero_above && R0 == 0; const unsigned azv = above_zero ? 1u : 0u;
         unsigned x[31];
@@ -486,7 +501,7 @@
 __device__ __forceinline__ unsigned xb_ld(unsigned* p)              { return __hip_atomic_load(p, __ATOMIC_RELAXED, __HIP_MEMORY_SCOPE_AGENT); }
 __device__ __forceinline__ unsigned xb_add(unsigned* p, unsigned v) { return __hip_atomic_fetch_add(p, v, __ATOMIC_RELAXED, __HIP_MEMORY_SCOPE_AGENT); }
 __device__ __forceinline__ unsigned xb_xcc_id() { return (unsigned)__builtin_amdgcn_s_getreg((3 << 11) | 20) & 0xFu; }
-#define XB_SPIN(cond, bar) do { unsigned _sp = 0; while (cond) { __builtin_amdgcn_s_sleep(1); \
+#define XB_SPIN(cond, bar) do { unsigned _sp = 0; while (cond) { __builtin_amdgcn_s_sleep(16); \
     if ((++_sp & 255u) == 0u) { if (xb_ld(&(bar)[XB_TMO])) break; if (_sp > XB_SPIN_CAP) { atomicAdd(&(bar)[XB_TMO], 1u); break; } } } } while (0)
 struct XcdBarrier { unsigned* bar; unsigned x; volatile LAS unsigned* st; };
 __device__ __forceinline__ XcdBarrier xcd_barrier_post(unsigned* bar, volatile LAS unsigned* st) {
@@ -535,6 +550,47 @@
     }
     __syncthreads();
 }
+struct EpiFinal {
+    static constexpr bool PERM = true, AFTER_DRAIN = false;
+    const pg8::bf16_t* hin; float* ss; const float* gain; float* out; PG8_LAS float* tab; XcdBarrier bar;
+    __device__ __forceinline__ void operator()(const pg8::f32x4 (&acc_)[2][2][4][2], const pg8::Unit& u, int wr, int wc, int fr, int fq, int tid, int& tab_pm) const {
+        using pg8::f32x4; using pg8::u32x4; constexpr int HALF = pg8::HALF, BM = pg8::BM;
+        f32x4 (&v)[2][2][4][2] = const_cast<f32x4 (&)[2][2][4][2]>(acc_);
+        const int row0 = u.pm * BM + wr * 64 + fr, col0 = u.pn * BM + wc * 32 + 8 * fq;
+        constexpr int DEPTH = MK_EPI_DEPTH;
+        u32x4 pre[8][2];
+#pragma unroll
+        for (int g = 0; g < DEPTH; ++g)
+#pragma unroll
+            for (int bj = 0; bj < 2; ++bj) pre[g][bj] = *(const u32x4*)(hin + (size_t)(row0 + (g >> 2) * HALF + (g & 3) * 16) * 1024 + col0 + bj * HALF);
+#pragma unroll
+        for (int g = 0; g < 8; ++g) { const int ai = g >> 2, m = g & 3; const int row = row0 + ai * HALF + m * 16; float q = 0.f;
+            if (g + DEPTH < 8) {
+#pragma unroll
+                for (int bj = 0; bj < 2; ++bj) pre[g + DEPTH][bj] = *(const u32x4*)(hin + (size_t)(row0 + ((g + DEPTH) >> 2) * HALF + ((g + DEPTH) & 3) * 16) * 1024 + col0 + bj * HALF); }
+#pragma unroll
+            for (int bj = 0; bj < 2; ++bj) { const u32x4 o = pre[g][bj];
+                const f32x4 r0 = {__uint_as_float(o.x << 16), __uint_as_float(o.x & 0xffff0000u), __uint_as_float(o.y << 16), __uint_as_float(o.y & 0xffff0000u)};
+                const f32x4 r1 = {__uint_as_float(o.z << 16), __uint_as_float(o.z & 0xffff0000u), __uint_as_float(o.w << 16), __uint_as_float(o.w & 0xffff0000u)};
+                const f32x4 v0 = r0 + v[ai][bj][m][0], v1 = r1 + v[ai][bj][m][1]; v[ai][bj][m][0] = v0; v[ai][bj][m][1] = v1;
+                q += (v0[0] * v0[0] + v0[1] * v0[1]) + (v0[2] * v0[2] + v0[3] * v0[3]) + (v1[0] * v1[0] + v1[1] * v1[1]) + (v1[2] * v1[2] + v1[3] * v1[3]); }
+            q += __shfl_xor(q, 16); q += __shfl_xor(q, 32);
+            if (fq == 0) ss[(size_t)row * 16 + u.pn * 4 + wc] = q; }
+        xcd_barrier(bar, tid == 0);
+        float rs[2][4]; pg8::rows_rstd(ss, u.pm, tab, wr, fr, tid, true, rs); tab_pm = -1;
+        f32x4 gv[2][2];
+#pragma unroll
+        for (int bj = 0; bj < 2; ++bj)
+#pragma unroll
+            for (int n = 0; n < 2; ++n) gv[bj][n] = *(const f32x4*)(gain + col0 + bj * HALF + 4 * n);
+#pragma unroll
+        for (int ai = 0; ai < 2; ++ai)
+#pragma unroll
+            for (int m = 0; m < 4; ++m) { const float r = rs[ai][m]; float* op = out + (size_t)(row0 + ai * HALF + m * 16) * 1024 + col0;
+#pragma unroll
+                for (int bj = 0; bj < 2; ++bj) { *(f32x4*)(op + bj * HALF) = v[ai][bj][m][0] * r * gv[bj][0]; *(f32x4*)(op + bj * HALF + 4) = v[ai][bj][m][1] * r * gv[bj][1]; } }
+    }
+};
 
 constexpr int CW_XCC = 8192;
 constexpr int CW_GRP = 8192 + 512;
@@ -549,13 +605,41 @@
         const unsigned old = xb_add(cnt, 1u);
         const unsigned target = (old / (unsigned)ng + 1u) * (unsigned)ng;
         unsigned sp = 0u;
-        while (xb_ld(cnt) < target) { __builtin_amdgcn_s_sleep(1);
+        while (xb_ld(cnt) < target) {
             if ((++sp & 255u) == 0u) { if (xb_ld(ctl + CW_GTMO)) break; if (sp > XB_SPIN_CAP) { atomicAdd(ctl + CW_GTMO, 1u); break; } } }
         __builtin_amdgcn_fence(__ATOMIC_ACQUIRE, "agent");
         asm volatile("s_waitcnt vmcnt(0)" ::: "memory");
     }
     __syncthreads();
 }
+__device__ __forceinline__ void group_arrive(unsigned* ctl, int gx, int ng, bool same_xcd, bool t0, volatile LAS unsigned* tgt) {
+    asm volatile("s_waitcnt vmcnt(0)" ::: "memory");
+    __syncthreads();
+    if (t0) {
+        if (!same_xcd) { __builtin_amdgcn_fence(__ATOMIC_RELEASE, "agent"); }
+        asm volatile("s_waitcnt vmcnt(0)" ::: "memory");
+        if (same_xcd) { __builtin_amdgcn_fence(__ATOMIC_ACQUIRE, "agent"); }
+        const unsigned old = xb_add(ctl + CW_GRP + 64 * gx, 1u);
+        const unsigned target = (old / (unsigned)ng + 1u) * (unsigned)ng;
+        tgt[0] = target; tgt[1] = (old + 1u == target) ? 1u : 0u; tgt[2] = same_xcd ? 1u : 0u;
+    }
+}
+__device__ __forceinline__ void group_wait(unsigned* ctl, int gx, bool t0, volatile LAS unsigned* tgt) {
+    if (t0) {
+        unsigned* cnt = ctl + CW_GRP + 64 * gx;
+        const unsigned target = tgt[0];
+        if (tgt[1] == 0u) { unsigned sp = 0u;
+            while (xb_ld(cnt) < target) {
+                if ((++sp & 255u) == 0u) { if (xb_ld(ctl + CW_GTMO)) break; if (sp > XB_SPIN_CAP) { atomicAdd(ctl + CW_GTMO, 1u); break; } } } }
+        if (tgt[2] == 0u) __builtin_amdgcn_fence(__ATOMIC_ACQUIRE, "agent");
+        asm volatile("s_waitcnt vmcnt(0)" ::: "memory");
+    }
+    asm volatile("s_waitcnt lgkmcnt(0)" ::: "memory"); __builtin_amdgcn_s_barrier(); asm volatile("" ::: "memory");
+}
+struct SeamWait {
+    unsigned* ctl; int gx; volatile LAS unsigned* tgt; bool pending; int wave;
+    __device__ __forceinline__ void operator()() const { if (pending) group_wait(ctl, gx, wave == 0 && pg8::lane_now() == 0, tgt); }
+};
 
 struct Args { const float* in[17]; float* out; unsigned char* ws; int ph_lo, ph_hi; };
 typedef const __attribute__((address_space(4))) Args CArgs;
@@ -662,10 +746,11 @@
     VM_WAIT(); __syncthreads();
     if (F.tid == 0) { __builtin_amdgcn_fence(__ATOMIC_RELEASE, "agent"); asm volatile("s_waitcnt vmcnt(0)" ::: "memory"); xb_add((unsigned*)(ap->ws + WS_CTL) + CW_WDONE, 1u); }
 }
-__device__ __forceinline__ void wait_weights(unsigned* ctl, volatile LAS unsigned* wst, unsigned G, bool t0) {
+constexpr int CW_W0DONE = 8192 + 512 + 64 * 11;
+__device__ __forceinline__ void wait_weights(unsigned* ctl, volatile LAS unsigned* wst, unsigned G, bool t0, int cw = CW_WDONE) {
     if (wst[0] == 0u) {
         if (t0) { unsigned sp = 0u;
-            while (xb_ld(ctl + CW_WDONE) < G) { __builtin_amdgcn_s_sleep(2); if ((++sp & 255u) == 0u) { if (xb_ld(ctl + CW_GTMO)) break; if (sp > XB_SPIN_CAP) { atomicAdd(ctl + CW_GTMO, 1u); break; } } }
+            while (xb_ld(ctl + cw) < G) { __builtin_amdgcn_s_sleep(2); if ((++sp & 255u) == 0u) { if (xb_ld(ctl + CW_GTMO)) break; if (sp > XB_SPIN_CAP) { atomicAdd(ctl + CW_GTMO, 1u); break; } } }
             __builtin_amdgcn_fence(__ATOMIC_ACQUIRE, "agent"); asm volatile("s_waitcnt vmcnt(0)" ::: "memory");
             wst[0] = 1u; }
         __syncthreads();
@@ -689,12 +774,23 @@
     }
 }
 __device__ __forceinline__ float wave_reduce16(float (&v)[16], int lane) {
-#define WR_STEP(NN, BIT) { const bool hi = (lane & (BIT)) != 0; _Pragma("unroll") for (int i = 0; i < (NN); ++i) { const float send = hi ? v[i] : v[i + (NN)], keep = hi ? v[i + (NN)] : v[i]; v[i] = keep + __shfl_xor(send, (BIT)); } }
-    WR_STEP(8, 32) WR_STEP(4, 16) WR_STEP(2, 8) WR_STEP(1, 4)
-#undef WR_STEP
-    float t = v[0] + __shfl_xor(v[0], 2); return t + __shfl_xor(t, 1);
-}
-__device__ __forceinline__ void conv_phase(const Frame& F, CArgs* ap, int l) {
+#pragma unroll
+    for (int i = 0; i < 8; ++i) { const auto r = __builtin_amdgcn_permlane32_swap(__float_as_uint(v[i]), __float_as_uint(v[i + 8]), false, false); v[i] = __uint_as_float(r[0]) + __uint_as_float(r[1]); }
+#pragma unroll
+    for (int i = 0; i < 4; ++i) { const auto r = __builtin_amdgcn_permlane16_swap(__float_as_uint(v[i]), __float_as_uint(v[i + 4]), false, false); v[i] = __uint_as_float(r[0]) + __uint_as_float(r[1]); }
+    { const bool hi = (lane & 8) != 0;
+#pragma unroll
+      for (int i = 0; i < 2; ++i) { const float send = hi ? v[i] : v[i + 2], keep = hi ? v[i + 2] : v[i];
+          v[i] = keep + __uint_as_float(__builtin_amdgcn_update_dpp(0u, __float_as_uint(send), 0x128  , 0xf, 0xf, true)); } }
+    { const bool hi = (lane & 4) != 0; const float send = hi ? v[0] : v[1], keep = hi ? v[1] : v[0];
+      unsigned t = __builtin_amdgcn_update_dpp(0u, __float_as_uint(send), 0x104  , 0xf, 0x5, false);
+      t = __builtin_amdgcn_update_dpp(t, __float_as_uint(send), 0x114  , 0xf, 0xa, false);
+      v[0] = keep + __uint_as_float(t); }
+    float t = v[0] + __uint_as_float(__builtin_amdgcn_update_dpp(0u, __float_as_uint(v[0]), 0x4E  , 0xf, 0xf, true));
+    return t + __uint_as_float(__builtin_amdgcn_update_dpp(0u, __float_as_uint(t), 0xB1  , 0xf, 0xf, true));
+}
+template <class Seam>
+__device__ __forceinline__ void conv_phase(const Frame& F, CArgs* ap, int l, const Seam& W) {
     const bf16* U = (const bf16*)(ap->ws + WS_U); bf16* V = (bf16*)(ap->ws + WS_V);
     const int ch = 128 * F.wave + 2 * F.lane;
     const float* wdw = ap->in[5] + (size_t)l * CW * D + ch;
@@ -704,15 +800,16 @@
     constexpr int NIT = M / 64, IPS = SEQ / 64, NCH = 64 / CR;
     const unsigned voff = (unsigned)ch * 2u;
     const int ib = F.grouped ? IPS * F.gx : 0, is = F.grouped ? F.gj : F.vcu, ist = F.grouped ? F.ng : F.G, ic = F.grouped ? IPS : NIT;
+    f32x2 w[CW];
+#pragma unroll
+    for (int j = 0; j < CW; ++j) w[j] = *(const f32x2*)(wdw + (size_t)j * D);
+    W();
     for (int il = is; il < ic; il += ist) { const int item = ib + il;
         const int sq = (item % IPS) * 64;
         const char* ub = (const char*)U + (size_t)(item / IPS) * SLAB + ((ptrdiff_t)sq - (CW - 1)) * (D * 2);
         unsigned xc[CWIN], xn[CR];
 #pragma unroll
         for (int i = 0; i < CWIN; ++i) xc[i] = *(const unsigned*)(ub + (ptrdiff_t)i * (D * 2) + voff);
-        f32x2 w[CW];
-#pragma unroll
-        for (int j = 0; j < CW; ++j) w[j] = *(const f32x2*)(wdw + (size_t)j * D);
 #pragma unroll 1
         for (int c = 0; c < NCH; ++c) {
             const int cn = c < NCH - 1 ? c + 1 : NCH - 1;
@@ -833,6 +930,8 @@
     PG8_LAS float* const tab = (PG8_LAS float*)(ldsb + TAB_OFF);
     const int wave_s = __builtin_amdgcn_readfirstlane((int)threadIdx.x >> 6);
     const int ph_hi = ap->ph_hi;
+    bool pend = false;
+    volatile LAS unsigned* const gtg = (volatile LAS unsigned*)(ldsb + MISC_OFF) + 28;
     for (int ph = ap->ph_lo; ph < ph_hi; ++ph) {
       int nrep = 1;
       if (MK_PROBE) { const int r_ = (ph - 2) % 9; const bool mid = ph > 1 && ph < NPH - 1;
@@ -847,7 +946,12 @@
         F.grouped = (G == 256); F.gx = bid % 8; F.gj = bid / 8; F.ng = G / 8;
         unsigned char* const ws = ap->ws; float* const SS = (float*)(ws + WS_SS);
         volatile LAS unsigned* const wst = (volatile LAS unsigned*)(ldsb + MISC_OFF) + 20;
+        if (MK_LAZY0 && F.grouped && ph >= 2) wait_weights((unsigned*)(ws + WS_CTL), (volatile LAS unsigned*)(ldsb + MISC_OFF) + 36, (unsigned)G, wave_s * 64 + pg8::lane_now() == 0, CW_W0DONE);
         if (ph >= 4) wait_weights((unsigned*)(ws + WS_CTL), wst, (unsigned)G, wave_s * 64 + pg8::lane_now() == 0);
+        const int r_ph = (ph >= 2 && ph < NPH - 1) ? (ph - 2) % 9 : -1;
+        const bool gemm_ph = r_ph == 0 || r_ph == 1 || r_ph == 2 || r_ph == 3 || r_ph == 4 || r_ph == 6 || r_ph == 7 || r_ph == 8;
+        if (pend && !gemm_ph && !(MK_FUSE_POOL && r_ph == 5) && ph != 1) { group_wait((unsigned*)(ws + WS_CTL), F.gx, wave_s == 0 && pg8::lane_now() == 0, gtg); pend = false; }
+        const SeamWait SW{(unsigned*)(ws + WS_CTL), F.gx, gtg, pend, wave_s};
         if (ph == 0) {
 #ifndef NO_P0
             asm volatile("; MARK P0 begin"); MKF(); p0a_phase(F, ap); asm volatile("; MARK P0 end");
@@ -860,7 +964,7 @@
         }
         else if (ph == NPH - 1) {
 #ifndef NO_FINAL
-            asm volatile("; MARK FINAL begin"); MKF(); final_phase(F, ap, SS + (size_t)8 * M * 16); asm volatile("; MARK FINAL end");
+            if (!(MK_FUSE_FINAL && F.grouped)) { asm volatile("; MARK FINAL begin"); MKF(); final_phase(F, ap, SS + (size_t)8 * M * 16); asm volatile("; MARK FINAL end"); }
 #endif
         }
         else {
@@ -872,11 +976,11 @@
                 pg8::Gemm g{hbc, (const bf16*)(ws + WS_WC1) + (size_t)lp * 2 * D * D, M, 2 * D, D, 0, (size_t)SEQ * D * 2}; pg8::StaticOrder S; S.init(M, 2 * D, G, bid);
                 pg8::EpiGlu E{(bf16*)(ws + WS_U), ap->in[4] + lp * 2 * D, SS + (size_t)kin * M * 16, tab};
 #ifndef NO_G1
-                asm volatile("; MARK G1 begin"); pg8::gemm_phase<pg8::EpiGlu, pg8::StaticOrder, true, true>(F.lds + RING_OFF, g, S, E, wave_s * 64 + pg8::lane_now()); asm volatile("; MARK G1 end");
+                asm volatile("; MARK G1 begin"); pg8::gemm_phase<pg8::EpiGlu, pg8::StaticOrder, true, true, SeamWait>(F.lds + RING_OFF, g, S, E, wave_s * 64 + pg8::lane_now(), SW); asm volatile("; MARK G1 end");
 #endif
             } else if (r == 1) {
 #ifndef NO_CONV
-                asm volatile("; MARK CONV begin"); MKF(); conv_phase(F, ap, lp); asm volatile("; MARK CONV end");
+                asm volatile("; MARK CONV begin"); MKF(); conv_phase(F, ap, lp, SW); asm volatile("; MARK CONV end");
 #endif
             }
             else if (r == 5) { if (!MK_FUSE_POOL) {
@@ -888,7 +992,7 @@
                 pg8::Gemm g{hbc, (const bf16*)(ws + WS_WM1) + (size_t)i * D * FF, M, FF, D, 0, (size_t)SEQ * D * 2}; typedef std::conditional<(MK_PROBE & 64) != 0, pg8::TwiceOrder, pg8::StaticOrder>::type Ord3; Ord3 S; S.init(M, FF, G, bid);
                 pg8::EpiRelu2 E{(bf16*)(ws + WS_T), FF, SS + (size_t)kin * M * 16, tab};
 #ifndef NO_G3
-                asm volatile("; MARK G3 begin"); pg8::gemm_phase<pg8::EpiRelu2, Ord3, true, true>(F.lds + RING_OFF, g, S, E, wave_s * 64 + pg8::lane_now()); asm volatile("; MARK G3 end");
+                asm volatile("; MARK G3 begin"); pg8::gemm_phase<pg8::EpiRelu2, Ord3, true, true, SeamWait>(F.lds + RING_OFF, g, S, E, wave_s * 64 + pg8::lane_now(), SW); asm volatile("; MARK G3 end");
 #endif
             } else {
                 pg8::Gemm g; const float* mbias = nullptr; const float* mbscale = nullptr; int kout;
@@ -901,30 +1005,40 @@
                     bf16* const hin_ = (lp == 0) ? hbA : hbB; bf16* const hout_ = (lp == 0) ? hbB : hbA;
                     pg8::EpiRes Ep{hout_, mbias, mbscale, SS + (size_t)kout * M * 16, hin_};
                     const pg8::PoolSrc psrc{hin_, SS + (size_t)(2 * i) * M * 16};
-                    pg8::pool_gemm_phase<pg8::EpiRes, pg8::StaticOrder>(F.lds + RING_OFF, (const bf16*)(ws + WS_WP) + (size_t)lp * D * GW, psrc, Sp, Ep, wave_s * 64 + pg8::lane_now());
+                    pg8::pool_gemm_phase<pg8::EpiRes, pg8::StaticOrder>(F.lds + RING_OFF, (const bf16*)(ws + WS_WP) + (size_t)lp * D * GW, psrc, Sp, Ep, wave_s * 64 + pg8::lane_now(), SW);
+                } else {
+                if (MK_FUSE_FINAL && F.grouped && ph == NPH - 2) {
+                    EpiFinal Ef{hbc, SS + (size_t)kout * M * 16, ap->in[16], ap->out, tab, bar};
+                    pg8::gemm_phase<EpiFinal, Ord2, true, true, SeamWait>(F.lds + RING_OFF, g, S, Ef, wave_s * 64 + pg8::lane_now(), SW);
                 } else {
                 pg8::EpiRes E{hbc, mbias, mbscale, SS + (size_t)kout * M * 16, hbc};
 #ifndef NO_G2
-                asm volatile("; MARK G2 begin"); pg8::gemm_phase<pg8::EpiRes, Ord2, true, true>(F.lds + RING_OFF, g, S, E, wave_s * 64 + pg8::lane_now()); asm volatile("; MARK G2 end");
-#endif
+                asm volatile("; MARK G2 begin"); pg8::gemm_phase<pg8::EpiRes, Ord2, true, true, SeamWait>(F.lds + RING_OFF, g, S, E, wave_s * 64 + pg8::lane_now(), SW); asm volatile("; MARK G2 end");
+#endif
+                }
                 }
             }
         }
+        if (gemm_ph) pend = false;
 #if !MK_PER_PHASE
         const int tid = wave_s * 64 + pg8::lane_now();
-        if (ph + 1 < ph_hi && !(MK_FUSE_POOL && ph > 1 && ph < NPH - 1 && (ph - 2) % 9 == 5)) {
+        if (ph + 1 < ph_hi && !(MK_FUSE_POOL && ph > 1 && ph < NPH - 1 && (ph - 2) % 9 == 5) && !(MK_FUSE_FINAL && F.grouped && ph == NPH - 2)) {
             if (ph == 1 && F.grouped) { }
-            else if (ph == 0 || !F.grouped || (MK_FUSE_POOL && ph == NPH - 2)) { xcd_barrier(bar, tid == 0); if (MK_PROBE & 32) xcd_barrier(bar, tid == 0); }
+            else if ((ph == 0 && !(MK_LAZY0 && F.grouped)) || !F.grouped || (MK_FUSE_POOL && ph == NPH - 2)) { xcd_barrier(bar, tid == 0); if (MK_PROBE & 32) xcd_barrier(bar, tid == 0); }
             else {
                 unsigned* ctl = (unsigned*)(ap->ws + WS_CTL);
+                if (ph == 0) {
+                    asm volatile("s_waitcnt vmcnt(0)" ::: "memory"); __syncthreads();
+                    if (tid == 0) { __builtin_amdgcn_fence(__ATOMIC_RELEASE, "agent"); asm volatile("s_waitcnt vmcnt(0)" ::: "memory"); xb_add(ctl + CW_W0DONE, 1u); } }
                 if (gst[0] == 0u) {
-                    if (tid == 0) { unsigned same = 1u;
-                        for (int k = 0; k < F.ng; ++k) same &= (xb_ld(ctl + CW_XCC + F.gx + 8 * k) == bar.x + 1u) ? 1u : 0u;
-                        gst[0] = same ? 1u : 2u; }
+                    if (tid == 0) { unsigned same = 1u, posted = 1u;
+                        for (int k = 0; k < F.ng; ++k) { const unsigned v = xb_ld(ctl + CW_XCC + F.gx + 8 * k); posted &= (v != 0u) ? 1u : 0u; same &= (v == bar.x + 1u) ? 1u : 0u; }
+                        gst[0] = posted ? (same ? 1u : 2u) : 0u; }
                     __syncthreads();
                 }
                 const bool same_xcd = gst[0] == 1u;
-                group_barrier(ctl, F.gx, F.ng, same_xcd, tid == 0); if (MK_PROBE & 32) group_barrier(ctl, F.gx, F.ng, same_xcd, tid == 0);
+                if (MK_PROBE & 32) group_barrier(ctl, F.gx, F.ng, same_xcd, tid == 0);
+                group_arrive(ctl, F.gx, F.ng, same_xcd, tid == 0, gtg); pend = true;
             }
         }
 #endif
```

Result: faster. 1.218 ms (-3.6%).
